# Kernel tuning notes

Hardware: AMD Instinct MI355X
Metric: run time of the kernel (lower is better)

The kernel has to match this reference:

```python
"""Bidirectional hybrid encoder trunk with parallel head groups (Hymba-style).

Each layer: RMSNorm -> ONE combined input projection whose columns are split into
three head groups that all read the same normalised input:
  A: chunked spatial-gating token MLP (gMLP SGU, 8 channel groups, full 128x128 W_s per group)
  B: bidirectional multi-scale retention (RetNet, chunkwise recurrent, 8 heads, one
     scan per direction with its own learned per-head decay), swish output gate
  C: windowed grouped-query attention (16 q heads / 4 kv heads, +-128 tokens,
     learned per-head sink logit), banded 128-query blocks, rotary positions
Group outputs are concatenated and sent through ONE output projection, added to the
residual; then RMSNorm -> squared-ReLU MLP (4*D_MODEL) -> residual add.
A final RMSNorm is applied after the last layer.

Inputs:  x (BATCH, SEQ, D_MODEL) float32, per-layer parameters stacked on a leading DEPTH axis.
Output:  (BATCH, SEQ, D_MODEL).
"""
import jax, jax.numpy as jnp
from jax import lax
import numpy as np

D_MODEL = 4096
BATCH = 4
SEQ = 4096
DEPTH = 2

HEAD_DIM = 128
CHUNK = 128
WINDOW = 128
ROPE_THETA = 10000.0
NORM_EPS = 1e-5
NEG_INF = -1e30
D_FF = 4 * D_MODEL
MIX_WIDTH = D_MODEL
SGU_WIDTH = MIX_WIDTH // 4
RET_WIDTH = MIX_WIDTH // 4
ATT_WIDTH = MIX_WIDTH - SGU_WIDTH - RET_WIDTH
N_SGU_GROUPS = SGU_WIDTH // HEAD_DIM
N_RET_HEADS = RET_WIDTH // HEAD_DIM
N_Q_HEADS = ATT_WIDTH // HEAD_DIM
N_KV_HEADS = N_Q_HEADS // 4
KV_WIDTH = N_KV_HEADS * HEAD_DIM
IN_WIDTHS = (SGU_WIDTH, SGU_WIDTH, RET_WIDTH, RET_WIDTH, RET_WIDTH, RET_WIDTH,
             ATT_WIDTH, KV_WIDTH, KV_WIDTH)
IN_WIDTH = sum(IN_WIDTHS)


def rms_norm(x, g):
    xf = x.astype(jnp.float32)
    y = xf * lax.rsqrt(jnp.mean(xf * xf, axis=-1, keepdims=True) + NORM_EPS)
    return (y * g.astype(jnp.float32)).astype(x.dtype)


def rope_tables(seq, dtype):
    pos = jnp.arange(seq, dtype=jnp.float32)
    inv = ROPE_THETA ** (-jnp.arange(0, HEAD_DIM, 2, dtype=jnp.float32) / HEAD_DIM)
    ang = pos[:, None] * inv[None, :]
    ang = jnp.concatenate([ang, ang], axis=-1)
    return jnp.cos(ang).astype(dtype), jnp.sin(ang).astype(dtype)


def apply_rope(t, cos, sin):
    t1, t2 = jnp.split(t, 2, axis=-1)
    rot = jnp.concatenate([-t2, t1], axis=-1)
    return t * cos[None, :, None, :] + rot * sin[None, :, None, :]


def spatial_gating(u, v, ln_g, ln_b, w_s, b_s):
    """gMLP spatial gating unit over chunks of CHUNK positions.
    u, v: (B, S, SGU_WIDTH); w_s: (G, C, C); b_s: (G, C)."""
    B, S, _ = u.shape
    u = jax.nn.gelu(u, approximate=False)
    v = jax.nn.gelu(v, approximate=False)
    vf = v.astype(jnp.float32)
    mu = jnp.mean(vf, axis=-1, keepdims=True)
    var = jnp.mean(jnp.square(vf - mu), axis=-1, keepdims=True)
    vn = ((vf - mu) * lax.rsqrt(var + NORM_EPS) * ln_g.astype(jnp.float32)
          + ln_b.astype(jnp.float32)).astype(v.dtype)
    vc = vn.reshape(B, S // CHUNK, CHUNK, N_SGU_GROUPS, HEAD_DIM)
    s = jnp.einsum('gij,bnjgd->bnigd', w_s, vc) + b_s.T[None, None, :, :, None]
    return u * s.reshape(B, S, SGU_WIDTH)


def retention_direction(q, k, v, log_gamma, include_diag):
    """Chunkwise-recurrent retention over past positions (m <= n, or m < n).
    q, k, v: (B, S, H, D); log_gamma: (H,) float32, negative."""
    B, S, H, D = q.shape
    N = S // CHUNK
    dt = q.dtype
    qc = q.reshape(B, N, CHUNK, H, D)
    kc = k.reshape(B, N, CHUNK, H, D)
    vc = v.reshape(B, N, CHUNK, H, D)
    idx = jnp.arange(CHUNK, dtype=jnp.float32)
    delta = idx[:, None] - idx[None, :]
    mask = (delta >= 0) if include_diag else (delta > 0)
    decay_in = jnp.where(mask[None],
                         jnp.exp(log_gamma[:, None, None] * jnp.maximum(delta, 0.0)[None]),
                         0.0)
    scores = jnp.einsum('bnihd,bnjhd->bnhij', qc, kc) * decay_in.astype(dt)[None, None]
    inner = jnp.einsum('bnhij,bnjhd->bnihd', scores, vc)
    w_k = jnp.exp(log_gamma[None, :] * (CHUNK - 1 - idx)[:, None]).astype(dt)
    kv = jnp.einsum('bnjhd,bnjhe->nbhde', kc * w_k[None, None, :, :, None], vc)
    kv = kv.astype(jnp.float32)
    chunk_decay = jnp.exp(log_gamma * CHUNK)[None, :, None, None]

    def step(state, kv_n):
        return chunk_decay * state + kv_n, state

    _, prev = lax.scan(step, jnp.zeros((B, H, D, D), jnp.float32), kv)
    w_q = jnp.exp(log_gamma[None, :] * (idx + 1.0)[:, None]).astype(dt)
    cross = jnp.einsum('bnihd,nbhde->bnihe', qc * w_q[None, None, :, :, None], prev.astype(dt))
    return (inner + cross).reshape(B, S, H, D)


def retention_mixer(q, k, v, g, log_decay_raw, cos, sin):
    """Bidirectional multi-scale retention. q,k,v: (B,S,H,D); g: (B,S,RET_WIDTH);
    log_decay_raw: (2, H) -> forward / backward log-decay = -exp(raw)."""
    B, S, H, D = q.shape
    q = apply_rope(q, cos, sin)
    k = apply_rope(k, cos, sin) * (D ** -0.5)
    log_gamma = -jnp.exp(log_decay_raw.astype(jnp.float32))
    fwd = retention_direction(q, k, v, log_gamma[0], True)
    bwd = jnp.flip(retention_direction(jnp.flip(q, 1), jnp.flip(k, 1), jnp.flip(v, 1),
                                       log_gamma[1], False), 1)
    rf = (fwd + bwd).astype(jnp.float32)
    rn = rf * lax.rsqrt(jnp.mean(rf * rf, axis=-1, keepdims=True) + NORM_EPS)
    return jax.nn.silu(g) * rn.reshape(B, S, H * D).astype(g.dtype)


def window_attention(q, k, v, sink, cos, sin):
    """Windowed GQA (|i-j| <= WINDOW) with per-head sink logit, banded blocks.
    q: (B,S,Hq,D); k, v: (B,S,Hkv,D); sink: (Hq,)."""
    B, S, _, D = q.shape
    N = S // CHUNK
    G = N_Q_HEADS // N_KV_HEADS
    q = apply_rope(q, cos, sin) * (D ** -0.5)
    k = apply_rope(k, cos, sin)
    qb = q.reshape(B, N, CHUNK, N_KV_HEADS, G, D)

    def neighbours(t):
        tp = jnp.pad(t, ((0, 0), (CHUNK, CHUNK), (0, 0), (0, 0)))
        tp = tp.reshape(B, N + 2, CHUNK, N_KV_HEADS, D)
        return jnp.concatenate([tp[:, :-2], tp[:, 1:-1], tp[:, 2:]], axis=2)

    kb, vb = neighbours(k), neighbours(v)
    s = jnp.einsum('bnikgd,bnjkd->bnkgij', qb, kb).astype(jnp.float32)
    qi = jnp.arange(CHUNK)
    kj = jnp.arange(3 * CHUNK)
    rel = kj[None, :] - CHUNK - qi[:, None]
    kpos = (jnp.arange(N)[:, None] - 1) * CHUNK + kj[None, :]
    valid = (jnp.abs(rel) <= WINDOW)[None] & ((kpos >= 0) & (kpos < S))[:, None, :]
    s = jnp.where(valid[None, :, None, None], s, NEG_INF)
    sink_f = sink.astype(jnp.float32).reshape(N_KV_HEADS, G)[None, None, :, :, None, None]
    m = jnp.maximum(jnp.max(s, axis=-1, keepdims=True), sink_f)
    p = jnp.exp(s - m)
    p = p / (jnp.sum(p, axis=-1, keepdims=True) + jnp.exp(sink_f - m))
    o = jnp.einsum('bnkgij,bnjkd->bnikgd', p.astype(v.dtype), vb)
    return o.reshape(B, S, ATT_WIDTH)


def hybrid_layer(x, ln_mix_g, w_in, sgu_ln_g, sgu_ln_b, sgu_w, sgu_b, ret_log_decay,
                 attn_sink, w_out, ln_mlp_g, w_up, w_down, cos, sin):
    B, S, _ = x.shape
    h = rms_norm(x, ln_mix_g)
    proj = h @ w_in
    splits = [int(o) for o in np.cumsum(IN_WIDTHS)[:-1]]
    u, v, rq, rk, rv, rg, aq, ak, av = jnp.split(proj, splits, axis=-1)
    a_out = spatial_gating(u, v, sgu_ln_g, sgu_ln_b, sgu_w, sgu_b)
    r_out = retention_mixer(rq.reshape(B, S, N_RET_HEADS, HEAD_DIM),
                            rk.reshape(B, S, N_RET_HEADS, HEAD_DIM),
                            rv.reshape(B, S, N_RET_HEADS, HEAD_DIM),
                            rg, ret_log_decay, cos, sin)
    c_out = window_attention(aq.reshape(B, S, N_Q_HEADS, HEAD_DIM),
                             ak.reshape(B, S, N_KV_HEADS, HEAD_DIM),
                             av.reshape(B, S, N_KV_HEADS, HEAD_DIM),
                             attn_sink, cos, sin)
    x = x + jnp.concatenate([a_out, r_out, c_out], axis=-1) @ w_out
    h = rms_norm(x, ln_mlp_g)
    x = x + jnp.square(jax.nn.relu(h @ w_up)) @ w_down
    return x


def setup_inputs(seed: int = 0) -> dict:
    key = jax.random.key(seed)
    ks = jax.random.split(key, 16)
    f32 = jnp.float32
    nrm = lambda k, shape: jax.random.normal(k, shape, dtype=f32)
    x = nrm(ks[0], (BATCH, SEQ, D_MODEL))
    ln_mix_g = 1.0 + 0.02 * nrm(ks[1], (DEPTH, D_MODEL))
    w_in = nrm(ks[2], (DEPTH, D_MODEL, IN_WIDTH)) * (D_MODEL ** -0.5)
    sgu_ln_g = 1.0 + 0.02 * nrm(ks[3], (DEPTH, SGU_WIDTH))
    sgu_ln_b = 0.02 * nrm(ks[4], (DEPTH, SGU_WIDTH))
    sgu_w = nrm(ks[5], (DEPTH, N_SGU_GROUPS, CHUNK, CHUNK)) * (CHUNK ** -0.5)
    sgu_b = 1.0 + 0.02 * nrm(ks[6], (DEPTH, N_SGU_GROUPS, CHUNK))
    p = 2.0 ** (-5.0 - jnp.arange(N_RET_HEADS, dtype=f32))
    base = jnp.log(-jnp.log1p(-p))
    ret_log_decay = base[None, None, :] + 0.1 * nrm(ks[7], (DEPTH, 2, N_RET_HEADS))
    attn_sink = nrm(ks[8], (DEPTH, N_Q_HEADS))
    w_out = nrm(ks[9], (DEPTH, MIX_WIDTH, D_MODEL)) * (MIX_WIDTH ** -0.5)
    ln_mlp_g = 1.0 + 0.02 * nrm(ks[10], (DEPTH, D_MODEL))
    w_up = nrm(ks[11], (DEPTH, D_MODEL, D_FF)) * (D_MODEL ** -0.5)
    w_down = nrm(ks[12], (DEPTH, D_FF, D_MODEL)) * (D_FF ** -0.5)
    final_norm_g = 1.0 + 0.02 * nrm(ks[13], (D_MODEL,))
    return {"x": x, "ln_mix_g": ln_mix_g, "w_in": w_in, "sgu_ln_g": sgu_ln_g,
            "sgu_ln_b": sgu_ln_b, "sgu_w": sgu_w, "sgu_b": sgu_b,
            "ret_log_decay": ret_log_decay, "attn_sink": attn_sink, "w_out": w_out,
            "ln_mlp_g": ln_mlp_g, "w_up": w_up, "w_down": w_down,
            "final_norm_g": final_norm_g}


def reference(x, ln_mix_g, w_in, sgu_ln_g, sgu_ln_b, sgu_w, sgu_b, ret_log_decay,
              attn_sink, w_out, ln_mlp_g, w_up, w_down, final_norm_g):
    cos, sin = rope_tables(x.shape[1], x.dtype)
    for l in range(DEPTH):
        x = hybrid_layer(x, ln_mix_g[l], w_in[l], sgu_ln_g[l], sgu_ln_b[l], sgu_w[l],
                         sgu_b[l], ret_log_decay[l], attn_sink[l], w_out[l],
                         ln_mlp_g[l], w_up[l], w_down[l], cos, sin)
    return rms_norm(x, final_norm_g)
```

## Files before the change

### kernel.hip

```cpp
#include <hip/hip_runtime.h>
#include <cstdio>
#include <cstdint>
namespace pg8 {
#define PG8_LAS __attribute__((address_space(3)))
typedef unsigned short bf16_t;
typedef short bf16x8 __attribute__((ext_vector_type(8)));
typedef float f32x4 __attribute__((ext_vector_type(4)));
typedef unsigned u32x4 __attribute__((ext_vector_type(4)));
constexpr int BM = 256, BK = 64, HALF = 128, HTB = HALF * BK * 2  , STAGE_BYTES = 8 * HTB, NXCD = 8, WGM = 8;

__host__ __device__ __forceinline__ int lds_byte(int r, int c) { const int st = (r >> 4) * 2 + (c >> 5), rr = r & 15, cc = c & 31, ob = rr * 64 + cc * 2; return st * 1024 + (ob ^ (((ob >> 9) & 1) << 5)); }
__host__ __device__ __forceinline__ void stage_rc(int b, int& R, int& C) { const int st = b / 1024, sb = b % 1024, swz = sb ^ (((sb >> 9) & 1) << 5); R = (st >> 1) * 16 + swz / 64; C = (st & 1) * 32 + (swz % 64) / 2; }
__host__ __device__ __forceinline__ int perm32(int rho) { const int n = rho >> 4, i = rho & 15; return 8 * (i >> 2) + 4 * n + (i & 3); }

struct Unit { int pm, pn; };
struct Gemm { const bf16_t* A; const bf16_t* Bt; int M, N, K, lda, ldb; };

struct StaticOrder {
    int nM, nN, nwg, G, c;
    __host__ __device__ void init(int M, int N, int G_, int c_) { nM = M / BM; nN = N / BM; nwg = nM * nN; G = G_; c = c_; }
    __host__ __device__ bool next(int i, Unit& u) const {
        const long L = (long)i * G + c; if (L >= nwg) return false;
        int wgid = (int)L; { const int q = nwg / NXCD, r = nwg % NXCD, xcd = wgid % NXCD, off = wgid / NXCD; wgid = (xcd < r ? xcd * (q + 1) : r * (q + 1) + (xcd - r) * q) + off; }
        const int nig = WGM * nN, gid = wgid / nig, fm = gid * WGM, gsz = (nM - fm) < WGM ? (nM - fm) : WGM;
        u.pm = fm + ((wgid % nig) % gsz); u.pn = (wgid % nig) / gsz; return true;
    }
    __device__ __forceinline__ void a_ready(const Unit&) const {}
    __device__ __forceinline__ void done(const Unit&) const {}
};

typedef float f32x2c_t __attribute__((ext_vector_type(2))); typedef __bf16 bf16x2c_t __attribute__((ext_vector_type(2)));
__device__ __forceinline__ unsigned cvt_pk_bf16(float lo, float hi) { const f32x2c_t v = {lo, hi}; return __builtin_bit_cast(unsigned, __builtin_convertvector(v, bf16x2c_t)); }
typedef float f32x2 __attribute__((ext_vector_type(2)));
__device__ __forceinline__ f32x2 gelu_pk(f32x2 v) {
    const f32x2 av = __builtin_elementwise_abs(v), d = av * 0.2316418882f + 1.0f;
    f32x2 t; t.x = __builtin_amdgcn_rcpf(d.x); t.y = __builtin_amdgcn_rcpf(d.y);
    f32x2 q = t * 0.5307027145f + (-0.7265760135f); q = q * t + 0.7107068705f; q = q * t + (-0.142248368f); q = q * t + 0.127414796f; q = q * t;
    const f32x2 s = (v * v) * (-0.72134752044f);
    f32x2 e; e.x = __builtin_amdgcn_exp2f(s.x); e.y = __builtin_amdgcn_exp2f(s.y);
    const f32x2 m = v * (q * e), r = v - m;
    f32x2 o; o.x = v.x < 0.f ? m.x : r.x; o.y = v.y < 0.f ? m.y : r.y; return o;
}

#ifndef EPI_NT
#define EPI_NT 0
#endif
#if EPI_NT
#define EPI_STORE16(p, v) __builtin_nontemporal_store((v), (u32x4*)(p))
#else
#define EPI_STORE16(p, v) (*(u32x4*)(p) = (v))
#endif
struct RowScale {
    const PG8_LAS float* tab;
    __device__ __forceinline__ float get(int pm, int rl) const { return tab[((pm >> 4) << 8) + rl]; }
};
struct EpiIn {
    static constexpr bool PERM = true, AFTER_DRAIN = false;
    bf16_t* O; int ldc; RowScale rs; const float* cosT; const float* sinT; float* sgup; int seq;
    __device__ __forceinline__ void operator()(const f32x4 (&acc)[2][2][4][2], const Unit& u, int wr, int wc, int fr, int fq) const {
        const int pn = u.pn, row0 = u.pm * BM + wr * 64 + fr;
        const bool rope = (pn >= 8 && pn < 16) || (pn >= 24 && pn < 34);
        if (rope) {
            const float qs = (pn >= 24 && pn < 32) ? 0.08838834764831845f * 1.4426950408889634f : ((pn >= 12 && pn < 16) ? 0.08838834764831845f : 1.0f);
            const int dp = 32 * (wc & 1) + 8 * fq, colr = pn * BM + 128 * (wc >> 1) + dp;
            f32x4 tc[4];
            { const float* cp = cosT + (size_t)(row0 & (seq - 1)) * 64 + dp; const float* sp = sinT + (size_t)(row0 & (seq - 1)) * 64 + dp;
              tc[0] = *(const f32x4*)cp; tc[1] = *(const f32x4*)(cp + 4); tc[2] = *(const f32x4*)sp; tc[3] = *(const f32x4*)(sp + 4); }
#pragma unroll
            for (int gi = 0; gi < 8; ++gi) { const int ai = gi >> 2, m = gi & 3;
                const int row = row0 + ai * HALF + m * 16; bf16_t* rowp = O + (size_t)row * ldc + colr;
                const f32x4 c0 = tc[0], c1 = tc[1], s0 = tc[2], s1 = tc[3];
                if (gi < 7) { const int rown = row0 + ((gi + 1) >> 2) * HALF + ((gi + 1) & 3) * 16;
                    const float* cp = cosT + (size_t)(rown & (seq - 1)) * 64 + dp; const float* sp = sinT + (size_t)(rown & (seq - 1)) * 64 + dp;
                    tc[0] = *(const f32x4*)cp; tc[1] = *(const f32x4*)(cp + 4); tc[2] = *(const f32x4*)sp; tc[3] = *(const f32x4*)(sp + 4); }
                const float rsc = rs.get(u.pm, wr * 64 + fr + ai * HALF + m * 16) * qs;
                const f32x4 l0 = acc[ai][0][m][0] * rsc, l1 = acc[ai][0][m][1] * rsc, h0 = acc[ai][1][m][0] * rsc, h1 = acc[ai][1][m][1] * rsc;
                const f32x4 ol0 = l0 * c0 - h0 * s0, ol1 = l1 * c1 - h1 * s1, oh0 = h0 * c0 + l0 * s0, oh1 = h1 * c1 + l1 * s1;
                u32x4 wl, wh;
                wl.x = cvt_pk_bf16(ol0[0], ol0[1]); wl.y = cvt_pk_bf16(ol0[2], ol0[3]); wl.z = cvt_pk_bf16(ol1[0], ol1[1]); wl.w = cvt_pk_bf16(ol1[2], ol1[3]);
                wh.x = cvt_pk_bf16(oh0[0], oh0[1]); wh.y = cvt_pk_bf16(oh0[2], oh0[3]); wh.z = cvt_pk_bf16(oh1[0], oh1[1]); wh.w = cvt_pk_bf16(oh1[2], oh1[3]);
                *(u32x4*)(rowp) = wl; *(u32x4*)(rowp + 64) = wh; }
        } else {
            const int col0 = pn * BM + wc * 32 + 8 * fq;
            const bool act = pn < 8, stats = pn >= 4 && pn < 8;
#pragma unroll
            for (int ai = 0; ai < 2; ++ai)
#pragma unroll
                for (int m = 0; m < 4; ++m) { const int row = row0 + ai * HALF + m * 16; bf16_t* rowp = O + (size_t)row * ldc + col0;
                    const float rsc = rs.get(u.pm, wr * 64 + fr + ai * HALF + m * 16);
                    float s = 0.f, ss = 0.f;
#pragma unroll
                    for (int bj = 0; bj < 2; ++bj) { f32x4 v0 = acc[ai][bj][m][0] * rsc, v1 = acc[ai][bj][m][1] * rsc;
                        if (act) { f32x2 a = gelu_pk((f32x2){v0[0], v0[1]}), b = gelu_pk((f32x2){v0[2], v0[3]}), c = gelu_pk((f32x2){v1[0], v1[1]}), d = gelu_pk((f32x2){v1[2], v1[3]});
                            v0 = (f32x4){a.x, a.y, b.x, b.y}; v1 = (f32x4){c.x, c.y, d.x, d.y};
                            s += ((v0[0] + v0[1]) + (v0[2] + v0[3])) + ((v1[0] + v1[1]) + (v1[2] + v1[3]));
                            ss += ((v0[0] * v0[0] + v0[1] * v0[1]) + (v0[2] * v0[2] + v0[3] * v0[3])) + ((v1[0] * v1[0] + v1[1] * v1[1]) + (v1[2] * v1[2] + v1[3] * v1[3])); }
                        u32x4 w; w.x = cvt_pk_bf16(v0[0], v0[1]); w.y = cvt_pk_bf16(v0[2], v0[3]); w.z = cvt_pk_bf16(v1[0], v1[1]); w.w = cvt_pk_bf16(v1[2], v1[3]);
                        *(u32x4*)(rowp + bj * HALF) = w; }
                    if (stats) { s += __shfl_xor(s, 16); ss += __shfl_xor(ss, 16); s += __shfl_xor(s, 32); ss += __shfl_xor(ss, 32);
                        if (fq == 0) *(f32x2*)(sgup + ((size_t)row * 16 + (pn - 4) * 4 + wc) * 2) = (f32x2){s, ss}; } }
        }
    }
};
struct EpiRelu2 {
    static constexpr bool PERM = true, AFTER_DRAIN = false;
    bf16_t* O; int ldc; RowScale rs;
    __device__ __forceinline__ void operator()(const f32x4 (&acc)[2][2][4][2], const Unit& u, int wr, int wc, int fr, int fq) const {
        const int row0 = u.pm * BM + wr * 64 + fr, col0 = u.pn * BM + wc * 32 + 8 * fq;
#pragma unroll
        for (int ai = 0; ai < 2; ++ai)
#pragma unroll
            for (int m = 0; m < 4; ++m) { bf16_t* rowp = O + (size_t)(row0 + ai * HALF + m * 16) * ldc + col0;
                const float rsc = rs.get(u.pm, wr * 64 + fr + ai * HALF + m * 16);
#pragma unroll
                for (int bj = 0; bj < 2; ++bj) { f32x4 v0 = acc[ai][bj][m][0] * rsc, v1 = acc[ai][bj][m][1] * rsc;
                    v0 = __builtin_elementwise_max(v0, (f32x4){0.f, 0.f, 0.f, 0.f}); v1 = __builtin_elementwise_max(v1, (f32x4){0.f, 0.f, 0.f, 0.f}); v0 = v0 * v0; v1 = v1 * v1;
                    u32x4 w; w.x = cvt_pk_bf16(v0[0], v0[1]); w.y = cvt_pk_bf16(v0[2], v0[3]); w.z = cvt_pk_bf16(v1[0], v1[1]); w.w = cvt_pk_bf16(v1[2], v1[3]);
                    EPI_STORE16(rowp + bj * HALF, w); } }
    }
};
struct EpiResB {
    static constexpr bool PERM = true, AFTER_DRAIN = false;
    bf16_t* X; int ldc; float* part;
    __device__ __forceinline__ void operator()(const f32x4 (&acc)[2][2][4][2], const Unit& u, int wr, int wc, int fr, int fq) const {
        const int row0 = u.pm * BM + wr * 64 + fr, col0 = u.pn * BM + wc * 32 + 8 * fq;
        u32x4 nb[2];
        { const bf16_t* rp = X + (size_t)row0 * ldc + col0; nb[0] = *(const u32x4*)(rp); nb[1] = *(const u32x4*)(rp + HALF); }
#pragma unroll
        for (int gi = 0; gi < 8; ++gi) { const int ai = gi >> 2, m = gi & 3;
            const int row = row0 + ai * HALF + m * 16; bf16_t* rowp = X + (size_t)row * ldc + col0;
            u32x4 b[2]; b[0] = nb[0]; b[1] = nb[1];
            if (gi < 7) { const bf16_t* rp = X + (size_t)(row0 + ((gi + 1) >> 2) * HALF + ((gi + 1) & 3) * 16) * ldc + col0; nb[0] = *(const u32x4*)(rp); nb[1] = *(const u32x4*)(rp + HALF); }
            float ss = 0.f;
#pragma unroll
            for (int bj = 0; bj < 2; ++bj) {
                f32x4 v0 = acc[ai][bj][m][0], v1 = acc[ai][bj][m][1];
                v0[0] += __uint_as_float(b[bj].x << 16); v0[1] += __uint_as_float(b[bj].x & 0xffff0000u); v0[2] += __uint_as_float(b[bj].y << 16); v0[3] += __uint_as_float(b[bj].y & 0xffff0000u);
                v1[0] += __uint_as_float(b[bj].z << 16); v1[1] += __uint_as_float(b[bj].z & 0xffff0000u); v1[2] += __uint_as_float(b[bj].w << 16); v1[3] += __uint_as_float(b[bj].w & 0xffff0000u);
                ss += ((v0[0] * v0[0] + v0[1] * v0[1]) + (v0[2] * v0[2] + v0[3] * v0[3])) + ((v1[0] * v1[0] + v1[1] * v1[1]) + (v1[2] * v1[2] + v1[3] * v1[3]));
                u32x4 w; w.x = cvt_pk_bf16(v0[0], v0[1]); w.y = cvt_pk_bf16(v0[2], v0[3]); w.z = cvt_pk_bf16(v1[0], v1[1]); w.w = cvt_pk_bf16(v1[2], v1[3]);
                *(u32x4*)(rowp + bj * HALF) = w; }
            ss += __shfl_xor(ss, 16); ss += __shfl_xor(ss, 32);
            if (fq == 0) part[(size_t)row * 64 + u.pn * 4 + wc] = ss; }
    }
};
struct EpiNone {
    static constexpr bool PERM = true, AFTER_DRAIN = false;
    float* sink;
    __device__ __forceinline__ void operator()(const f32x4 (&acc)[2][2][4][2], const Unit& u, int wr, int wc, int fr, int fq) const {
        f32x4 s = (f32x4){0.f, 0.f, 0.f, 0.f};
#pragma unroll
        for (int ai = 0; ai < 2; ++ai)
#pragma unroll
            for (int bj = 0; bj < 2; ++bj)
#pragma unroll
                for (int m = 0; m < 4; ++m)
#pragma unroll
                    for (int n = 0; n < 2; ++n) s += acc[ai][bj][m][n];
        if (u.pm < 0) sink[threadIdx.x] = (s[0] + s[1]) + (s[2] + s[3]);
    }
};
struct SameTileOrder : StaticOrder {
    __host__ __device__ bool next(int i, Unit& u) const { Unit t; const bool ok = StaticOrder::next(i, t);
#if defined(PROBE_G) && PROBE_G == 4
        u.pm = 0; u.pn = t.pn;
#elif defined(PROBE_G) && PROBE_G == 5
        u.pm = t.pm; u.pn = 0;
#else
        u.pm = 0; u.pn = 0;
#endif
        return ok; }
};
struct BlockOrder {
    int nN, nU, c;
    __host__ __device__ void init(int M, int N, int, int c_) { nN = N / BM; nU = (M / BM) * nN; c = c_; }
    __host__ __device__ int rp0() const { return 4 * ((c & 7) >> 1) + ((c >> 3) & 3); }
    __host__ __device__ bool next(int i, Unit& u) const {
        const int xcd = c & 7, j = c >> 3, L = 256 * i + (8 * (xcd & 1) + (j >> 2)) * 16 + 4 * (xcd >> 1) + (j & 3);
        if (L >= nU) return false;
        const int rb = L / (16 * nN), rem = L - rb * 16 * nN;
        u.pm = 16 * rb + (rem & 15); u.pn = rem >> 4; return true;
    }
    __device__ __forceinline__ void a_ready(const Unit&) const {}
    __device__ __forceinline__ void done(const Unit&) const {}
};
template <class Epi, class Sched, bool ALIGN_EPI = false, bool SP2 = false>
__device__ __forceinline__ void gemm_phase(PG8_LAS unsigned char* lds, const Gemm g, const Sched& S, const Epi& E) {
    int tid = threadIdx.x; asm volatile("" : "+v"(tid));
    const int wid = __builtin_amdgcn_readfirstlane(tid >> 6), lane = tid & 63, wr = wid >> 2, wc = wid & 3, fr = lane & 15, fq = lane >> 4;
    const int K = g.K, nt = K / BK;
    unsigned voffA[2], voffB[2];
#pragma unroll
    for (int i = 0; i < 2; ++i) { int R, C; stage_rc(tid * 16 + i * 8192, R, C); const int Rb = Epi::PERM ? ((R & ~31) + perm32(R & 31)) : R;
        voffA[i] = (unsigned)(R * g.lda + C) * 2u; voffB[i] = (unsigned)(Rb * g.ldb + C) * 2u; }
    const size_t kstep = (size_t)(BK * 2);
    const size_t hstepA = (size_t)HALF * g.lda * 2, hstepB = (size_t)HALF * g.ldb * 2;
    const size_t tstepA = 2 * hstepA, tstepB = 2 * hstepB;
    const unsigned ldsw = (unsigned)wid * 1024u;
    const int aoff = lds_byte(wr * 64 + fr, fq * 8), boff = lds_byte(wc * 32 + fr, fq * 8);
#define PG8_SA(b, h) (((b) * 2 + (h)) * HTB)
#define PG8_SB(b, h) ((4 + (b) * 2 + (h)) * HTB)
#define PG8_STAGE(bufoff, gbase, voff) do { _Pragma("unroll") for (int _i = 0; _i < 2; ++_i) \
        __builtin_amdgcn_global_load_lds((const unsigned*)((const char*)(gbase) + (voff)[_i]), (PG8_LAS unsigned*)(lds + (bufoff) + ldsw + _i * 8192), 16, 0, 0); } while (0)
#define PG8_LDA(dst, b, h) do { _Pragma("unroll") for (int m = 0; m < 4; ++m) _Pragma("unroll") for (int k = 0; k < 2; ++k) dst[m][k] = *(const PG8_LAS bf16x8*)(lds + PG8_SA(b, h) + aoff + m * 2048 + k * 1024); } while (0)
#define PG8_LDB(dst, b, h) do { _Pragma("unroll") for (int n = 0; n < 2; ++n) _Pragma("unroll") for (int k = 0; k < 2; ++k) dst[n][k] = *(const PG8_LAS bf16x8*)(lds + PG8_SB(b, h) + boff + n * 2048 + k * 1024); } while (0)
#define PG8_MMA(ai, bj, At, Bt) do { __builtin_amdgcn_s_setprio(1); _Pragma("unroll") for (int m = 0; m < 4; ++m) _Pragma("unroll") for (int n = 0; n < 2; ++n) _Pragma("unroll") for (int k = 0; k < 2; ++k) \
        acc[ai][bj][m][n] = __builtin_amdgcn_mfma_f32_16x16x32_bf16(Bt[n][k], At[m][k], acc[ai][bj][m][n], 0, 0, 0); __builtin_amdgcn_s_setprio(0); } while (0)
#define PG8_WAIT_V(n) asm volatile("s_waitcnt vmcnt(" #n ")" ::: "memory")
#define PG8_WAIT_L(n) asm volatile("s_waitcnt lgkmcnt(" #n ")" ::: "memory")
#define PG8_BAR __builtin_amdgcn_s_barrier()
#define PG8_SCHED __builtin_amdgcn_sched_barrier(0)
    Unit cur, nxt; int ui = 0;
    if (!S.next(0, cur)) return;
    f32x4 acc[2][2][4][2];
#pragma unroll
    for (int a = 0; a < 2; ++a)
#pragma unroll
        for (int b = 0; b < 2; ++b)
#pragma unroll
            for (int m = 0; m < 4; ++m)
#pragma unroll
                for (int n = 0; n < 2; ++n) acc[a][b][m][n] = (f32x4){0.f, 0.f, 0.f, 0.f};
    bf16x8 At[4][2], B0[2][2], B1[2][2];
    const char* cA = (const char*)g.A + (size_t)cur.pm * tstepA; const char* cB = (const char*)g.Bt + (size_t)cur.pn * tstepB;
    S.a_ready(cur);
    if constexpr (SP2) {
        PG8_STAGE(PG8_SB(0, 0), cB, voffB); PG8_STAGE(PG8_SB(0, 1), cB + hstepB, voffB); PG8_STAGE(PG8_SA(0, 0), cA, voffA); PG8_STAGE(PG8_SA(0, 1), cA + hstepA, voffA);
        if (wr == 1) PG8_BAR;
        PG8_WAIT_V(2); PG8_BAR;
        PG8_STAGE(PG8_SB(1, 0), cB + kstep, voffB); PG8_STAGE(PG8_SA(1, 0), cA + kstep, voffA); PG8_STAGE(PG8_SB(1, 1), cB + hstepB + kstep, voffB);
        PG8_WAIT_V(6); PG8_BAR;
    } else {
        PG8_STAGE(PG8_SB(0, 0), cB, voffB); PG8_STAGE(PG8_SA(0, 0), cA, voffA); PG8_STAGE(PG8_SB(0, 1), cB + hstepB, voffB); PG8_STAGE(PG8_SA(0, 1), cA + hstepA, voffA);
        if (wr == 1) PG8_BAR;
        PG8_WAIT_V(4); PG8_BAR;
        PG8_STAGE(PG8_SB(1, 0), cB + kstep, voffB); PG8_STAGE(PG8_SA(1, 0), cA + kstep, voffA); PG8_STAGE(PG8_SB(1, 1), cB + hstepB + kstep, voffB);
        PG8_WAIT_V(6); PG8_BAR;
    }
    for (;;) {
        const bool has_next = S.next(ui + 1, nxt);
        const char* nA = has_next ? (const char*)g.A + (size_t)nxt.pm * tstepA : cA; const char* nB = has_next ? (const char*)g.Bt + (size_t)nxt.pn * tstepB : cB;
        for (int t = 0; t < nt; t += 2) {
            const bool last = (t == nt - 2);
            const char* a1 = cA + (size_t)(t + 1) * kstep;
            const char* a2 = last ? nA : cA + (size_t)(t + 2) * kstep; const char* b2 = last ? nB : cB + (size_t)(t + 2) * kstep;
            const char* a3 = a2 + kstep; const char* b3 = b2 + kstep;
            if (last && has_next) S.a_ready(nxt);
            if constexpr (SP2) {
            PG8_LDB(B0, 0, 0); PG8_LDB(B1, 0, 1); PG8_SCHED; PG8_LDA(At, 0, 0); PG8_STAGE(PG8_SA(1, 1), a1 + hstepA, voffA);
            PG8_WAIT_V(8); PG8_WAIT_L(0); PG8_BAR; PG8_MMA(0, 0, At, B0); PG8_MMA(0, 1, At, B1); PG8_BAR; PG8_SCHED;
            PG8_LDA(At, 0, 1); PG8_STAGE(PG8_SB(0, 0), b2, voffB); PG8_STAGE(PG8_SB(0, 1), b2 + hstepB, voffB); PG8_STAGE(PG8_SA(0, 0), a2, voffA);
            PG8_WAIT_V(8); PG8_WAIT_L(0); PG8_BAR; PG8_MMA(1, 0, At, B0); PG8_MMA(1, 1, At, B1); PG8_BAR; PG8_SCHED;
            PG8_LDB(B0, 1, 0); PG8_LDB(B1, 1, 1); PG8_SCHED; PG8_LDA(At, 1, 0); PG8_STAGE(PG8_SA(0, 1), a2 + hstepA, voffA);
            PG8_WAIT_V(8); PG8_WAIT_L(0); PG8_BAR; PG8_MMA(0, 0, At, B0); PG8_MMA(0, 1, At, B1); PG8_BAR; PG8_SCHED;
            PG8_LDA(At, 1, 1); PG8_STAGE(PG8_SB(1, 0), b3, voffB); PG8_STAGE(PG8_SB(1, 1), b3 + hstepB, voffB); PG8_STAGE(PG8_SA(1, 0), a3, voffA);
            PG8_WAIT_V(8); PG8_WAIT_L(0); PG8_BAR; PG8_MMA(1, 0, At, B0); PG8_MMA(1, 1, At, B1); PG8_BAR; PG8_SCHED;
            } else {
            PG8_LDB(B0, 0, 0); PG8_SCHED; PG8_LDA(At, 0, 0); PG8_STAGE(PG8_SA(1, 1), a1 + hstepA, voffA);
            PG8_WAIT_L(8); PG8_BAR; PG8_WAIT_L(0); PG8_MMA(0, 0, At, B0); PG8_BAR; PG8_SCHED;
            PG8_LDB(B1, 0, 1); PG8_STAGE(PG8_SB(0, 0), b2, voffB);
            PG8_BAR; PG8_WAIT_L(0); PG8_MMA(0, 1, At, B1); PG8_BAR;
            PG8_LDA(At, 0, 1); PG8_STAGE(PG8_SA(0, 0), a2, voffA);
            PG8_BAR; PG8_WAIT_L(0); PG8_MMA(1, 0, At, B0); PG8_BAR; PG8_SCHED;
            PG8_STAGE(PG8_SB(0, 1), b2 + hstepB, voffB);
            PG8_WAIT_V(6); PG8_BAR; PG8_MMA(1, 1, At, B1); PG8_BAR;
            PG8_LDB(B0, 1, 0); PG8_SCHED; PG8_LDA(At, 1, 0); PG8_STAGE(PG8_SA(0, 1), a2 + hstepA, voffA);
            PG8_WAIT_L(8); PG8_BAR; PG8_WAIT_L(0); PG8_MMA(0, 0, At, B0); PG8_BAR; PG8_SCHED;
            PG8_LDB(B1, 1, 1); PG8_STAGE(PG8_SB(1, 0), b3, voffB);
            PG8_BAR; PG8_WAIT_L(0); PG8_MMA(0, 1, At, B1); PG8_BAR;
            PG8_LDA(At, 1, 1); PG8_STAGE(PG8_SA(1, 0), a3, voffA);
            PG8_BAR; PG8_WAIT_L(0); PG8_MMA(1, 0, At, B0); PG8_BAR; PG8_SCHED;
            PG8_STAGE(PG8_SB(1, 1), b3 + hstepB, voffB);
            PG8_WAIT_V(6); PG8_BAR; PG8_MMA(1, 1, At, B1); PG8_BAR;
            }
        }
        if constexpr (ALIGN_EPI) { if (wr == 0) PG8_BAR; }
        if constexpr (!Epi::AFTER_DRAIN) { E(acc, cur, wr, wc, fr, fq); S.done(cur); }
        if (!has_next) break;
#pragma unroll
        for (int a = 0; a < 2; ++a)
#pragma unroll
            for (int b = 0; b < 2; ++b)
#pragma unroll
                for (int m = 0; m < 4; ++m)
#pragma unroll
                    for (int n = 0; n < 2; ++n) acc[a][b][m][n] = (f32x4){0.f, 0.f, 0.f, 0.f};
        cur = nxt; cA = nA; cB = nB; ++ui;
        if constexpr (ALIGN_EPI) { if (wr == 1) PG8_BAR; }
    }
    PG8_WAIT_V(0);
    if constexpr (!ALIGN_EPI) { if (wr == 0) PG8_BAR; }
    PG8_BAR;
    if constexpr (Epi::AFTER_DRAIN) { E.fused(acc, cur, wr, wc, fr, fq, lds, wid, lane); S.done(cur); }
#undef PG8_SA
#undef PG8_SB
#undef PG8_STAGE
#undef PG8_LDA
#undef PG8_LDB
#undef PG8_MMA
#undef PG8_WAIT_V
#undef PG8_WAIT_L
#undef PG8_BAR
#undef PG8_SCHED
}
}
constexpr int BATCH = 4, SEQ = 4096, DM = 4096, DEPTH = 2, HDIM = 128, CHUNK = 128, NCH = SEQ / CHUNK;
constexpr int M = BATCH * SEQ;
constexpr int DFF = 4 * DM;
#ifndef PITCH_PAD
#define PITCH_PAD 64
#endif
constexpr int LDH = DFF + PITCH_PAD;
constexpr int INW = 9216;
constexpr int C_U = 0, C_V = 1024, C_RQ = 2048, C_RK = 3072, C_RV = 4096, C_RG = 5120, C_AQ = 6144, C_AK = 8192, C_AV = 8704;
constexpr int MIX_A = 0, MIX_R = 1024, MIX_C = 2048;
constexpr int NRH = 8, NQH = 16, NSG = 8;
constexpr float NORM_EPS = 1e-5f;
constexpr float QK_SCALE = 0.08838834764831845f;
constexpr float LOG2E = 1.4426950408889634f;

constexpr size_t MiB = 1u << 20;
constexpr size_t WS_CTL = 0, CTL_ZERO_BYTES = 1 * MiB;
constexpr size_t WS_COS = 1 * MiB, WS_SIN = 2 * MiB;
constexpr size_t WS_WIN = 4 * MiB;
constexpr size_t WS_WOUT = WS_WIN + 144 * MiB;
constexpr size_t WS_WUP = WS_WOUT + 64 * MiB;
constexpr size_t WS_WDN = WS_WUP + 256 * MiB;
constexpr size_t WS_H = WS_WDN + 260 * MiB;
constexpr size_t WS_PROJ = WS_H + 128 * MiB;
constexpr size_t WS_MIX = WS_PROJ + 288 * MiB;
constexpr size_t WS_HID = WS_MIX + 128 * MiB;
constexpr size_t WS_ST = WS_HID;
constexpr size_t WS_RSA = WS_HID + 520 * MiB;
constexpr size_t WS_RSB = WS_RSA + 4 * MiB;
constexpr size_t WS_SGUP = WS_RSB + 4 * MiB;
constexpr size_t WS_END = WS_SGUP + 2 * MiB;
static_assert(WS_END == 1802 * MiB && (size_t)M * LDH * 2 <= 520 * MiB && (size_t)DEPTH * DM * LDH * 2 <= 260 * MiB, "ws map");
constexpr int CW_BAR = 4096;
constexpr int CW_Q = 16384;

constexpr int RSTD_OFF = 131072;
constexpr int RING_BYTES = 139264;
constexpr int LDSCTL_OFF = RING_BYTES, MISC_OFF = LDSCTL_OFF + 320;
constexpr int LDS_BYTES = 147456;
constexpr int NWAVES = 8;

#define GAS __attribute__((address_space(1)))
#define LAS __attribute__((address_space(3)))
typedef unsigned short bf16;
typedef unsigned v4u __attribute__((ext_vector_type(4)));
typedef unsigned v2u __attribute__((ext_vector_type(2)));
typedef float f32x4 __attribute__((ext_vector_type(4)));
typedef short bf16x8 __attribute__((ext_vector_type(8)));
typedef short s16x4 __attribute__((ext_vector_type(4)));
typedef LAS unsigned char* ldsp;
#define LDS_WAIT() asm volatile("s_waitcnt lgkmcnt(0)" ::: "memory")
#define VM_WAIT() asm volatile("s_waitcnt vmcnt(0)" ::: "memory")
using pg8::cvt_pk_bf16;
__device__ __forceinline__ float bf_lo(unsigned w) { return __uint_as_float(w << 16); }
__device__ __forceinline__ float bf_hi(unsigned w) { return __uint_as_float(w & 0xffff0000u); }

#define XB_TMO      128
#define XB_XCNT(j)  (256  + 64 * (j))
#define XB_XSUB(j)  (1280 + 64 * (j))
#define XB_XGEN(j)  (2304 + 64 * (j))
#define XB_TOP      3328
#define XB_TOPGEN   3392
#define XCD_BAR_WORDS 3456
#define XB_SPIN_CAP (1u << 18)

__device__ __forceinline__ unsigned xb_ld(unsigned* p)              { return __hip_atomic_load(p, __ATOMIC_RELAXED, __HIP_MEMORY_SCOPE_AGENT); }
__device__ __forceinline__ unsigned xb_add(unsigned* p, unsigned v) { return __hip_atomic_fetch_add(p, v, __ATOMIC_RELAXED, __HIP_MEMORY_SCOPE_AGENT); }
__device__ __forceinline__ unsigned xb_xcc_id() { return (unsigned)__builtin_amdgcn_s_getreg((3 << 11) | 20) & 0xFu; }
#define XB_SPIN(cond, bar) do { unsigned _sp = 0; while (cond) { __builtin_amdgcn_s_sleep(1); \
    if ((++_sp & 255u) == 0u) { if (xb_ld(&(bar)[XB_TMO])) break; if (_sp > XB_SPIN_CAP) { atomicAdd(&(bar)[XB_TMO], 1u); break; } } } } while (0)

struct XcdBarrier {
    unsigned* bar; unsigned x;
    volatile LAS unsigned* st;
};

__device__ __forceinline__ XcdBarrier xcd_barrier_post(unsigned* bar, volatile LAS unsigned* st) {
    XcdBarrier b; b.bar = bar; b.x = xb_xcc_id(); b.st = st;
    if (threadIdx.x == 0) (void)xb_add(&bar[XB_XCNT(b.x)], 1u);
    return b;
}
__device__ __forceinline__ void xcd_barrier_complete(unsigned* bar, unsigned x, unsigned& nloc, unsigned& nx) {
    const unsigned G = gridDim.x * gridDim.y * gridDim.z;
    unsigned sum, cnt, mine, sp = 0u;
    for (;;) {
        sum = 0u; cnt = 0u; mine = 0u;
#pragma unroll
        for (unsigned j = 0; j < 16; ++j) { const unsigned c = xb_ld(&bar[XB_XCNT(j)]); sum += c; cnt += (c > 0u) ? 1u : 0u; mine = (j == x) ? c : mine; }
        if (sum == G) break;
        __builtin_amdgcn_s_sleep(1);
        if ((++sp & 255u) == 0u) { if (xb_ld(&bar[XB_TMO])) break; if (sp > XB_SPIN_CAP) { atomicAdd(&bar[XB_TMO], 1u); break; } }
    }
    nloc = mine > 0u ? mine : 1u; nx = cnt > 0u ? cnt : 1u;
}

__device__ __forceinline__ void xcd_barrier(const XcdBarrier& b) {
    asm volatile("s_waitcnt vmcnt(0)" ::: "memory");
    __syncthreads();
    if (threadIdx.x == 0) {
        unsigned* bar = b.bar;
        __builtin_amdgcn_s_waitcnt(0);
        unsigned nloc = b.st[0], nx = b.st[1];
        if (nloc == 0u) { xcd_barrier_complete(bar, b.x, nloc, nx); b.st[0] = nloc; b.st[1] = nx; }
        const unsigned old = xb_add(&bar[XB_XSUB(b.x)], 1u);
        const unsigned gen = old / nloc;
        if (old + 1u == (gen + 1u) * nloc) {
            __builtin_amdgcn_fence(__ATOMIC_RELEASE, "agent");
            asm volatile("s_waitcnt vmcnt(0)" ::: "memory");
            const unsigned og = xb_add(&bar[XB_TOP], 1u);
            const unsigned tg = og / nx;
            if (og + 1u == (tg + 1u) * nx) xb_add(&bar[XB_TOPGEN], 1u);
            else XB_SPIN(xb_ld(&bar[XB_TOPGEN]) == tg, bar);
            __builtin_amdgcn_fence(__ATOMIC_ACQUIRE, "agent");
            xb_add(&bar[XB_XGEN(b.x)], 1u);
            asm volatile("s_waitcnt vmcnt(0)" ::: "memory");
        } else {
            XB_SPIN(xb_ld(&bar[XB_XGEN(b.x)]) == gen, bar);
            __builtin_amdgcn_fence(__ATOMIC_ACQUIRE, "agent");
            asm volatile("s_waitcnt vmcnt(0)" ::: "memory");
        }
    }
    __syncthreads();
}
constexpr unsigned TP = 272u, TILE_BYTES = 128u * TP;
__device__ __forceinline__ unsigned offb(unsigned row, unsigned ch) { return TP * row + 16u * ch; }
__device__ __forceinline__ bf16x8 frag_row(ldsp rb, int idx, int ks) { return *(const LAS bf16x8*)(rb + 16u * TP * idx + 64u * ks); }
__device__ __forceinline__ bf16x8 frag_tr(ldsp tb, int idx, int ks) {
    const s16x4 lo = __builtin_bit_cast(s16x4, __builtin_amdgcn_ds_read_tr16_b64_v4i16((LAS s16x4*)(tb + 32u * TP * ks + 32u * idx)));
    const s16x4 hi = __builtin_bit_cast(s16x4, __builtin_amdgcn_ds_read_tr16_b64_v4i16((LAS s16x4*)(tb + 32u * TP * ks + 4u * TP + 32u * idx)));
    return (bf16x8){lo[0], lo[1], lo[2], lo[3], hi[0], hi[1], hi[2], hi[3]};
}
__device__ __forceinline__ ldsp row_base(ldsp T, int lane) { return T + TP * (unsigned)(lane & 15) + 16u * (unsigned)(lane >> 4); }
__device__ __forceinline__ ldsp tr_base(ldsp T, int lane) { return T + TP * (8u * (unsigned)(lane >> 4) + (((unsigned)lane & 15u) >> 2)) + 8u * ((unsigned)lane & 3u); }
template <bool A_TR, bool B_TR>
__device__ __forceinline__ void mm128(f32x4 (&acc)[8], ldsp TA, ldsp TB, int w, int lane) {
    const ldsp ab = A_TR ? tr_base(TA, lane) + 32u * w : row_base(TA, lane) + 16u * TP * w;
    const ldsp bb = B_TR ? tr_base(TB, lane) : row_base(TB, lane);
#pragma unroll
    for (int ks = 0; ks < 4; ++ks) {
        const bf16x8 a = A_TR ? frag_tr(ab, 0, ks) : frag_row(ab, 0, ks);
#pragma unroll
        for (int c = 0; c < 8; ++c) {
            const bf16x8 b = B_TR ? frag_tr(bb, c, ks) : frag_row(bb, c, ks);
            acc[c] = __builtin_amdgcn_mfma_f32_16x16x32_bf16(b, a, acc[c], 0, 0, 0);
        }
    }
}
__device__ __forceinline__ void zero8(f32x4 (&a)[8]) {
#pragma unroll
    for (int c = 0; c < 8; ++c) a[c] = (f32x4){0.f, 0.f, 0.f, 0.f};
}
struct TileRegs { v4u v[4]; };
__device__ __forceinline__ void tile_fetch(TileRegs& t, const bf16* src, size_t ld, int tid) {
#pragma unroll
    for (int i = 0; i < 4; ++i) { const int ck = tid + 512 * i, r = ck >> 4, ch = ck & 15; t.v[i] = *(const v4u*)(src + (size_t)r * ld + 8 * ch); }
}
__device__ __forceinline__ void tile_put(ldsp T, const TileRegs& t, int tid) {
#pragma unroll
    for (int i = 0; i < 4; ++i) { const int ck = tid + 512 * i, r = ck >> 4, ch = ck & 15; *(LAS v4u*)(T + offb(r, ch)) = t.v[i]; }
}
__device__ __forceinline__ void tile_put_scaled(ldsp T, const TileRegs& t, float l2, float a0, float a1, int tid) {
#pragma unroll
    for (int i = 0; i < 4; ++i) { const int ck = tid + 512 * i, r = ck >> 4, ch = ck & 15;
        const float sc = __builtin_amdgcn_exp2f(l2 * (a0 + a1 * (float)r));
        v4u o;
#pragma unroll
        for (int k = 0; k < 4; ++k) o[k] = cvt_pk_bf16(bf_lo(t.v[i][k]) * sc, bf_hi(t.v[i][k]) * sc);
        *(LAS v4u*)(T + offb(r, ch)) = o; }
}
__device__ __forceinline__ void tile_put_frag(ldsp T, const TileRegs& t, int tid) {
#pragma unroll
    for (int i = 0; i < 4; ++i) { const int q = tid + 512 * i; *(LAS v4u*)(T + offb(16 * (q >> 8) + (q & 15), (q >> 4) & 15)) = t.v[i]; }
}
__device__ __forceinline__ void load_tile(ldsp T, const bf16* src, size_t ld, int tid) { TileRegs t; tile_fetch(t, src, ld, tid); tile_put(T, t, tid); }
__device__ __forceinline__ void store_acc_tile(ldsp T, const f32x4 (&a)[8], int w, int lane) {
    const unsigned fr = lane & 15, fq = lane >> 4, row = 16u * w + fr;
#pragma unroll
    for (int c = 0; c < 8; ++c) { v2u v; v[0] = cvt_pk_bf16(a[c][0], a[c][1]); v[1] = cvt_pk_bf16(a[c][2], a[c][3]);
        *(LAS v2u*)(T + offb(row, 2u * c + (fq >> 1)) + 8u * (fq & 1)) = v; }
}
__device__ __forceinline__ float wave_sum(float v) {
#pragma unroll
    for (int o = 1; o < 64; o <<= 1) v += __shfl_xor(v, o);
    return v;
}

__host__ __device__ __forceinline__ bool win_rope_tile(int t) { return (t >= 8 && t < 16) || (t >= 24 && t < 34); }
__host__ __device__ __forceinline__ int win_phys_col(int n) { if (!win_rope_tile(n >> 8)) return n; const int cl = n & 255; return (n & ~255) | (cl & 63) | ((cl & 64) << 1) | ((cl & 128) >> 1); }
template <bool PERMUTE>
__device__ __forceinline__ void cvt_tile64(const float* W, int K, int N, bf16* WT, int ldo, const float* gk, LAS float* scr, int tile, int lane) {
    const int nblk = N >> 6, kb = tile / nblk, nb = tile - kb * nblk, k0 = 64 * kb, n0 = 64 * nb;
    const int lk = lane >> 4, ln = (lane & 15) * 4;
#pragma unroll
    for (int hh = 0; hh < 2; ++hh) {
        f32x4 v[8];
#pragma unroll
        for (int i = 0; i < 8; ++i) v[i] = *(const f32x4*)(W + (size_t)(k0 + 32 * hh + 4 * i + lk) * N + n0 + ln);
#pragma unroll
        for (int i = 0; i < 8; ++i) { const int kk = 32 * hh + 4 * i + lk; const float g = gk ? gk[k0 + kk] : 1.0f; LAS float* d = scr + kk * 65 + ln;
            d[0] = v[i][0] * g; d[1] = v[i][1] * g; d[2] = v[i][2] * g; d[3] = v[i][3] * g; }
    }
    LDS_WAIT(); asm volatile("" ::: "memory");
    const int kc = lane & 7, nrow0 = PERMUTE ? win_phys_col(n0) : n0;
#pragma unroll
    for (int j = 0; j < 8; ++j) { const int n = (lane >> 3) + 8 * j; const LAS float* s = scr + (8 * kc) * 65 + n;
        v4u o; o[0] = cvt_pk_bf16(s[0 * 65], s[1 * 65]); o[1] = cvt_pk_bf16(s[2 * 65], s[3 * 65]); o[2] = cvt_pk_bf16(s[4 * 65], s[5 * 65]); o[3] = cvt_pk_bf16(s[6 * 65], s[7 * 65]);
        *(v4u*)(WT + (size_t)(nrow0 + n) * ldo + k0 + 8 * kc) = o; }
    LDS_WAIT(); asm volatile("" ::: "memory");
}
struct CvtCtx { const float* w_in; const float* w_out; const float* w_up; const float* w_down; const float* g_mix; const float* g_mlp; bf16* WinT; bf16* WoutT; bf16* WupT; bf16* WdnT; };
constexpr int CVT_IN = (DM / 64) * (INW / 64) / 8, CVT_OUT = (DM / 64) * (DM / 64) / 8, CVT_UP = (DM / 64) * (DFF / 64) / 8, CVT_DN = (DFF / 64) * (DM / 64) / 8;
__host__ __device__ constexpr int cvt_batch_items(int batch) { return batch == 0 ? CVT_OUT + CVT_UP + CVT_DN + CVT_IN : CVT_OUT + CVT_UP + CVT_DN; }
__device__ __forceinline__ void cvt_item(const CvtCtx& c, int batch, int wi, LAS float* scr, int wave, int lane) {
    const int l = batch;
    if (wi < CVT_OUT) { cvt_tile64<false>(c.w_out + (size_t)l * DM * DM, DM, DM, c.WoutT + (size_t)l * DM * DM, DM, nullptr, scr, 8 * wi + wave, lane); return; } wi -= CVT_OUT;
    if (wi < CVT_UP) { cvt_tile64<false>(c.w_up + (size_t)l * DM * DFF, DM, DFF, c.WupT + (size_t)l * DFF * DM, DM, c.g_mlp + l * DM, scr, 8 * wi + wave, lane); return; } wi -= CVT_UP;
    if (wi < CVT_DN) { cvt_tile64<false>(c.w_down + (size_t)l * DFF * DM, DFF, DM, c.WdnT + (size_t)l * DM * LDH, LDH, nullptr, scr, 8 * wi + wave, lane); return; } wi -= CVT_DN;
    cvt_tile64<true>(c.w_in + (size_t)1 * DM * INW, DM, INW, c.WinT + (size_t)1 * INW * DM, DM, c.g_mix + 1 * DM, scr, 8 * wi + wave, lane);
}
struct KArgs { const float* in[14]; float* out; unsigned char* ws; int ph_lo, ph_hi; };
__device__ __forceinline__ void cvt_step(int batch, int& ci, int nmax, ldsp lds, int tid, int hi = 1 << 30) {
    const int total = cvt_batch_items(batch) < hi ? cvt_batch_items(batch) : hi;
    if (nmax <= 0 || ci >= total) return;
    const int lane = tid & 63, wave = __builtin_amdgcn_readfirstlane(tid >> 6);
    LAS float* scr = (LAS float*)(lds + wave * 16640);
    const __attribute__((address_space(4))) KArgs* ka = (const __attribute__((address_space(4))) KArgs*)__builtin_amdgcn_kernarg_segment_ptr();
    asm volatile("" : "+s"(ka));
    unsigned char* ws = ka->ws;
    const CvtCtx c{ka->in[2], ka->in[9], ka->in[11], ka->in[12], ka->in[1], ka->in[10], (bf16*)(ws + WS_WIN), (bf16*)(ws + WS_WOUT), (bf16*)(ws + WS_WUP), (bf16*)(ws + WS_WDN)};
    __syncthreads();
    for (int r = 0; r < nmax && ci < total; ++r, ci += 256) cvt_item(c, batch, ci, scr, wave, lane);
    __syncthreads();
}

struct AttnItem { int hq, n, b, kh, jb0, jb1; size_t row0; };
__device__ __forceinline__ AttnItem attn_decode(int unit) {
    AttnItem a; a.hq = unit & 15; a.n = (unit >> 4) & 31; a.b = unit >> 9; a.kh = a.hq >> 2;
    a.jb0 = a.n > 0 ? a.n - 1 : 0; a.jb1 = a.n < NCH - 1 ? a.n + 1 : NCH - 1; a.row0 = (size_t)a.b * SEQ + (size_t)a.n * CHUNK; return a;
}
__device__ __forceinline__ void attn_queue(ldsp lds, const bf16* proj, bf16* mix, const float* sink, unsigned* qw, volatile LAS int* qslot, int nitems, int tid) {
    const int lane = tid & 63, w = __builtin_amdgcn_readfirstlane(tid >> 6), fr = lane & 15, fq = lane >> 4;
    const ldsp TK = lds, TV = lds + TILE_BYTES, TPp = lds + 2 * TILE_BYTES;
    const int i = 16 * w + fr;
    const ldsp kb = row_base(TK, lane), pb = row_base(TPp, lane) + 16u * TP * w, vb = tr_base(TV, lane);
    __syncthreads();
    if (tid == 0) *qslot = (int)__hip_atomic_fetch_add(qw, 1u, __ATOMIC_RELAXED, __HIP_MEMORY_SCOPE_AGENT);
    __syncthreads();
    int item = *qslot;
    bf16x8 qf[4]; TileRegs rk, rv;
    if (item < nitems) { const AttnItem a = attn_decode(item);
        const bf16* qrow = proj + (a.row0 + i) * INW + C_AQ + a.hq * HDIM + 8 * fq;
#pragma unroll
        for (int ks = 0; ks < 4; ++ks) qf[ks] = *(const bf16x8*)(qrow + 32 * ks);
        const bf16* kv0 = proj + ((size_t)a.b * SEQ + (size_t)a.jb0 * CHUNK) * INW + a.kh * HDIM; tile_fetch(rk, kv0 + C_AK, INW, tid); tile_fetch(rv, kv0 + C_AV, INW, tid); }
    while (item < nitems) {
        const AttnItem a = attn_decode(item);
        int nxt = 0; if (tid == 0) nxt = (int)__hip_atomic_fetch_add(qw, 1u, __ATOMIC_RELAXED, __HIP_MEMORY_SCOPE_AGENT);
        float mrun = sink[a.hq] * LOG2E, lrun = 1.0f;
        f32x4 O[8]; zero8(O);
        int item_next = nitems;
        for (int jb = a.jb0; jb <= a.jb1; ++jb) {
            __syncthreads();
            tile_put(TK, rk, tid); tile_put(TV, rv, tid);
            if (jb == a.jb1) item_next = *qslot;
            __syncthreads();
            if (jb < a.jb1) { const bf16* kv1 = proj + ((size_t)a.b * SEQ + (size_t)(jb + 1) * CHUNK) * INW + a.kh * HDIM; tile_fetch(rk, kv1 + C_AK, INW, tid); tile_fetch(rv, kv1 + C_AV, INW, tid); }
            const int rel = jb - a.n;
            const bool h0 = rel <= 0 ? (rel == 0 || w <= 3) : true, h1 = rel >= 0 ? (rel == 0 || w >= 4) : true;
            f32x4 S[8]; zero8(S);
            if (h0) {
#pragma unroll
                for (int ks = 0; ks < 4; ++ks)
#pragma unroll
                    for (int c = 0; c < 4; ++c) S[c] = __builtin_amdgcn_mfma_f32_16x16x32_bf16(frag_row(kb, c, ks), qf[ks], S[c], 0, 0, 0); }
            if (h1) {
#pragma unroll
                for (int ks = 0; ks < 4; ++ks)
#pragma unroll
                    for (int c = 4; c < 8; ++c) S[c] = __builtin_amdgcn_mfma_f32_16x16x32_bf16(frag_row(kb, c, ks), qf[ks], S[c], 0, 0, 0); }
            if (jb == a.jb0 && tid == 0) *qslot = nxt;
            if (jb == a.jb1 && item_next < nitems) {
                const AttnItem an = attn_decode(item_next);
                const bf16* qrow = proj + (an.row0 + i) * INW + C_AQ + an.hq * HDIM + 8 * fq;
#pragma unroll
                for (int ks = 0; ks < 4; ++ks) qf[ks] = *(const bf16x8*)(qrow + 32 * ks);
                const bf16* kv0 = proj + ((size_t)an.b * SEQ + (size_t)an.jb0 * CHUNK) * INW + an.kh * HDIM; tile_fetch(rk, kv0 + C_AK, INW, tid); tile_fetch(rv, kv0 + C_AV, INW, tid); }
            float mx = -1e30f;
#pragma unroll
            for (int c = 0; c < 8; ++c) {
                if (rel != 0 && c == w) {
#pragma unroll
                    for (int j = 0; j < 4; ++j) { const int col = 16 * c + 4 * fq + j; const bool valid = rel < 0 ? (col >= i) : (col <= i);
                        const float s = valid ? S[c][j] : -1e30f; S[c][j] = s; mx = fmaxf(mx, s); }
                } else if (rel == 0 || (rel < 0 ? c > w : c < w)) {
                    mx = fmaxf(fmaxf(mx, fmaxf(S[c][0], S[c][1])), fmaxf(S[c][2], S[c][3])); } }
            mx = fmaxf(mx, __shfl_xor(mx, 16)); mx = fmaxf(mx, __shfl_xor(mx, 32));
            const float mnew = fmaxf(mrun, mx), alpha = __builtin_amdgcn_exp2f(mrun - mnew);
            float rs = 0.f;
#pragma unroll
            for (int c = 0; c < 8; ++c) {
                if (rel == 0 || (rel < 0 ? c >= w : c <= w)) {
#pragma unroll
                    for (int j = 0; j < 4; ++j) { const float p = __builtin_amdgcn_exp2f(S[c][j] - mnew); S[c][j] = p; rs += p; }
                } else S[c] = (f32x4){0.f, 0.f, 0.f, 0.f}; }
            rs += __shfl_xor(rs, 16); rs += __shfl_xor(rs, 32);
            lrun = lrun * alpha + rs; mrun = mnew;
#pragma unroll
            for (int c = 0; c < 8; ++c) O[c] = O[c] * alpha;
            store_acc_tile(TPp, S, w, lane);
            LDS_WAIT();
            if (h0) {
#pragma unroll
                for (int ks = 0; ks < 2; ++ks) { const bf16x8 pa = frag_row(pb, 0, ks);
#pragma unroll
                    for (int c = 0; c < 8; ++c) O[c] = __builtin_amdgcn_mfma_f32_16x16x32_bf16(frag_tr(vb, c, ks), pa, O[c], 0, 0, 0); } }
            if (h1) {
#pragma unroll
                for (int ks = 2; ks < 4; ++ks) { const bf16x8 pa = frag_row(pb, 0, ks);
#pragma unroll
                    for (int c = 0; c < 8; ++c) O[c] = __builtin_amdgcn_mfma_f32_16x16x32_bf16(frag_tr(vb, c, ks), pa, O[c], 0, 0, 0); } }
        }
        const float inv = 1.0f / lrun;
#pragma unroll
        for (int c = 0; c < 8; ++c) O[c] = O[c] * inv;
        store_acc_tile(TPp, O, w, lane);
        LDS_WAIT();
        bf16* obase = mix + (a.row0 + 16 * w) * DM + MIX_C + a.hq * HDIM;
#pragma unroll
        for (int k = 0; k < 4; ++k) { const int q = lane + 64 * k, r = q >> 4, ch = q & 15;
            *(v4u*)(obase + (size_t)r * DM + 8 * ch) = *(const LAS v4u*)(TPp + offb(16 * w + r, ch)); }
        item = item_next;
    }
}

struct SguRegs { f32x4 ws[8]; TileRegs rv; f32x4 sp[2]; };
__device__ __forceinline__ void sgu_fetch(SguRegs& R, const bf16* proj, const float* sgup, const float* w_s, int unit, int tid) {
    const int g = unit & 7, n = (unit >> 3) & 31, b = unit >> 8;
    const size_t row0 = (size_t)b * SEQ + (size_t)n * CHUNK;
    const float* ws = w_s + (size_t)g * CHUNK * CHUNK;
#pragma unroll
    for (int i = 0; i < 4; ++i) { const int ck = tid + 512 * i, r = ck >> 4, ch = ck & 15; R.ws[2 * i] = *(const f32x4*)(ws + r * 128 + 8 * ch); R.ws[2 * i + 1] = *(const f32x4*)(ws + r * 128 + 8 * ch + 4); }
    tile_fetch(R.rv, proj + row0 * INW + C_V + g * HDIM, INW, tid);
    const f32x4* p = (const f32x4*)(sgup + ((row0 + (tid >> 2)) * 16 + 4 * (tid & 3)) * 2); R.sp[0] = p[0]; R.sp[1] = p[1];
}
__device__ __forceinline__ void sgu_queue(ldsp lds, const bf16* proj, bf16* mix, const float* sgup, const float* ln_g, const float* ln_b, const float* w_s, const float* b_s,
                                          unsigned* qw, volatile LAS int* qslot, int nitems, int tid) {
    const int lane = tid & 63, w = __builtin_amdgcn_readfirstlane(tid >> 6), fr = lane & 15;
    const ldsp TA = lds, TB = lds + TILE_BYTES;
    LAS float* stat = (LAS float*)(lds + 3 * TILE_BYTES);
    __syncthreads();
    if (tid == 0) *qslot = (int)__hip_atomic_fetch_add(qw, 1u, __ATOMIC_RELAXED, __HIP_MEMORY_SCOPE_AGENT);
    __syncthreads();
    int item = *qslot;
    SguRegs R;
    if (item < nitems) sgu_fetch(R, proj, sgup, w_s, item, tid);
    while (item < nitems) {
        const int g = item & 7, n = (item >> 3) & 31, b = item >> 8;
        const size_t row0 = (size_t)b * SEQ + (size_t)n * CHUNK;
        int nxt = 0; if (tid == 0) nxt = (int)__hip_atomic_fetch_add(qw, 1u, __ATOMIC_RELAXED, __HIP_MEMORY_SCOPE_AGENT);
        __syncthreads();
        { const int tok = tid >> 2, q = tid & 3;
          float s = (R.sp[0][0] + R.sp[0][2]) + (R.sp[1][0] + R.sp[1][2]), ss = (R.sp[0][1] + R.sp[0][3]) + (R.sp[1][1] + R.sp[1][3]);
          s += __shfl_xor(s, 1); ss += __shfl_xor(ss, 1); s += __shfl_xor(s, 2); ss += __shfl_xor(ss, 2);
          const float mean = s * (1.f / 1024.f), var = fmaxf(ss * (1.f / 1024.f) - mean * mean, 0.f);
          if (q == 0) { stat[2 * tok] = mean; stat[2 * tok + 1] = rsqrtf(var + NORM_EPS); } }
#pragma unroll
        for (int i = 0; i < 4; ++i) { const int ck = tid + 512 * i, r = ck >> 4, ch = ck & 15;
            const f32x4 x = R.ws[2 * i], y = R.ws[2 * i + 1];
            v4u v; v[0] = cvt_pk_bf16(x[0], x[1]); v[1] = cvt_pk_bf16(x[2], x[3]); v[2] = cvt_pk_bf16(y[0], y[1]); v[3] = cvt_pk_bf16(y[2], y[3]);
            *(LAS v4u*)(TA + offb(r, ch)) = v; }
        __syncthreads();
#pragma unroll
        for (int i = 0; i < 4; ++i) { const int ck = tid + 512 * i, r = ck >> 4, ch = ck & 15;
            const v4u v = R.rv.v[i];
            const float mean = stat[2 * r], rstd = stat[2 * r + 1];
            const f32x4 g0 = *(const f32x4*)(ln_g + g * HDIM + 8 * ch), g1 = *(const f32x4*)(ln_g + g * HDIM + 8 * ch + 4);
            const f32x4 b0 = *(const f32x4*)(ln_b + g * HDIM + 8 * ch), b1 = *(const f32x4*)(ln_b + g * HDIM + 8 * ch + 4);
            v4u o;
            o[0] = cvt_pk_bf16((bf_lo(v[0]) - mean) * rstd * g0[0] + b0[0], (bf_hi(v[0]) - mean) * rstd * g0[1] + b0[1]);
            o[1] = cvt_pk_bf16((bf_lo(v[1]) - mean) * rstd * g0[2] + b0[2], (bf_hi(v[1]) - mean) * rstd * g0[3] + b0[3]);
            o[2] = cvt_pk_bf16((bf_lo(v[2]) - mean) * rstd * g1[0] + b1[0], (bf_hi(v[2]) - mean) * rstd * g1[1] + b1[1]);
            o[3] = cvt_pk_bf16((bf_lo(v[3]) - mean) * rstd * g1[2] + b1[2], (bf_hi(v[3]) - mean) * rstd * g1[3] + b1[3]);
            *(LAS v4u*)(TB + offb(r, ch)) = o; }
        if (tid == 0) *qslot = nxt;
        const bf16* ubase = proj + (row0 + 16 * w) * INW + C_U + g * HDIM;
        v4u ur[4];
#pragma unroll
        for (int k = 0; k < 4; ++k) { const int q = lane + 64 * k; ur[k] = *(const v4u*)(ubase + (size_t)(q >> 4) * INW + 8 * (q & 15)); }
        const float bs = b_s[g * CHUNK + 16 * w + fr];
        __syncthreads();
        const int item_next = *qslot;
        if (item_next < nitems) sgu_fetch(R, proj, sgup, w_s, item_next, tid);
        f32x4 acc[8]; zero8(acc);
        mm128<false, true>(acc, TA, TB, w, lane);
#pragma unroll
        for (int c = 0; c < 8; ++c) acc[c] = acc[c] + bs;
        store_acc_tile(TA, acc, w, lane);
        LDS_WAIT();
        bf16* obase = mix + (row0 + 16 * w) * DM + MIX_A + g * HDIM;
#pragma unroll
        for (int k = 0; k < 4; ++k) { const int q = lane + 64 * k, r = q >> 4, ch = q & 15;
            const v4u s = *(const LAS v4u*)(TA + offb(16 * w + r, ch)), u = ur[k];
            v4u o;
#pragma unroll
            for (int e = 0; e < 4; ++e) o[e] = cvt_pk_bf16(bf_lo(u[e]) * bf_lo(s[e]), bf_hi(u[e]) * bf_hi(s[e]));
            *(v4u*)(obase + (size_t)r * DM + 8 * ch) = o; }
        item = item_next;
    }
}

__device__ __forceinline__ void ret_chain(ldsp lds, const bf16* proj, bf16* st, const float* ldr, int item, int tid) {
    const int lane = tid & 63, w = __builtin_amdgcn_readfirstlane(tid >> 6), fr = lane & 15, fq = lane >> 4;
    const int h = item & 7, b = (item >> 3) & 3, dir = item >> 5;
    const float l2 = -__expf(ldr[dir * NRH + h]) * LOG2E, cd = __builtin_amdgcn_exp2f(l2 * (float)CHUNK);
    const float a0 = dir ? 0.f : 127.f, a1 = dir ? 1.f : -1.f;
    const int n0 = dir ? NCH - 1 : 0, step = dir ? -1 : 1;
    const bf16* src = proj + (size_t)b * SEQ * INW + h * HDIM;
    bf16* stp = st + (((size_t)dir * BATCH + b) * NRH + h) * (size_t)NCH * (HDIM * HDIM) + (size_t)((16 * w + (fq >> 1)) * 16 + fr) * 8 + 4 * (fq & 1);
    TileRegs rvA, rkA, rvB, rkB;
    tile_fetch(rvA, src + (size_t)n0 * CHUNK * INW + C_RV, INW, tid); tile_fetch(rkA, src + (size_t)n0 * CHUNK * INW + C_RK, INW, tid);
    tile_fetch(rvB, src + (size_t)(n0 + step) * CHUNK * INW + C_RV, INW, tid); tile_fetch(rkB, src + (size_t)(n0 + step) * CHUNK * INW + C_RK, INW, tid);
    __syncthreads();
    tile_put(lds, rvA, tid); tile_put_scaled(lds + TILE_BYTES, rkA, l2, a0, a1, tid);
    __syncthreads();
    f32x4 acc[8]; zero8(acc);
#define CHAIN_STEP(T, RVF, RKF, RVW, RKW) do { const int t_ = (T), n = n0 + step * t_, cur = t_ & 1; \
        const ldsp TV = lds + (cur ? 2 * TILE_BYTES : 0), TKW = TV + TILE_BYTES, TVn = lds + (cur ? 0 : 2 * TILE_BYTES), TKWn = TVn + TILE_BYTES; \
        if (t_ + 2 < NCH) { const size_t o_ = (size_t)(n + 2 * step) * CHUNK * INW; tile_fetch(RVF, src + o_ + C_RV, INW, tid); tile_fetch(RKF, src + o_ + C_RK, INW, tid); } \
        bf16* o = stp + (size_t)n * (HDIM * HDIM); \
        _Pragma("unroll") for (int c = 0; c < 8; ++c) { v2u v; v[0] = cvt_pk_bf16(acc[c][0], acc[c][1]); v[1] = cvt_pk_bf16(acc[c][2], acc[c][3]); *(v2u*)(o + 256 * c) = v; } \
        if (t_ + 1 < NCH) { \
            _Pragma("unroll") for (int c = 0; c < 8; ++c) acc[c] = acc[c] * cd; \
            mm128<true, true>(acc, TV, TKW, w, lane); \
            tile_put(TVn, RVW, tid); tile_put_scaled(TKWn, RKW, l2, a0, a1, tid); } \
        __syncthreads(); } while (0)
    for (int t = 0; t < NCH; t += 2) {
        CHAIN_STEP(t, rvA, rkA, rvB, rkB);
        CHAIN_STEP(t + 1, rvB, rkB, rvA, rkA);
    }
#undef CHAIN_STEP
}

__device__ __forceinline__ void retout_unit(ldsp lds, const bf16* proj, const bf16* st, bf16* mix, const float* ldr, int unit, int tid) {
    const int lane = tid & 63, w = __builtin_amdgcn_readfirstlane(tid >> 6), fr = lane & 15, fq = lane >> 4;
    const int h = unit & 7, n = (unit >> 3) & 31, b = unit >> 8;
    const ldsp TQ = lds, TK = lds + TILE_BYTES, TV = lds + 2 * TILE_BYTES, TS = lds + 3 * TILE_BYTES;
    const size_t row0 = (size_t)b * SEQ + (size_t)n * CHUNK;
    const float l2f = -__expf(ldr[h]) * LOG2E, l2b = -__expf(ldr[NRH + h]) * LOG2E;
    const bf16* stf = st + ((((size_t)0 * BATCH + b) * NRH + h) * NCH + n) * (size_t)(HDIM * HDIM);
    const bf16* stb = st + ((((size_t)1 * BATCH + b) * NRH + h) * NCH + n) * (size_t)(HDIM * HDIM);
    TileRegs r0, r1, r2, r3;
    tile_fetch(r0, proj + row0 * INW + C_RQ + h * HDIM, INW, tid); tile_fetch(r1, proj + row0 * INW + C_RK + h * HDIM, INW, tid);
    tile_fetch(r2, proj + row0 * INW + C_RV + h * HDIM, INW, tid); tile_fetch(r3, stf, HDIM, tid);
    __syncthreads();
    tile_put(TQ, r0, tid); tile_put(TK, r1, tid); tile_put(TV, r2, tid); tile_put_frag(TS, r3, tid);
    tile_fetch(r3, stb, HDIM, tid);
    __syncthreads();
    const int i = 16 * w + fr;
    f32x4 P[8]; zero8(P);
    mm128<false, false>(P, TQ, TK, w, lane);
#pragma unroll
    for (int c = 0; c < 8; ++c)
#pragma unroll
        for (int j = 0; j < 4; ++j) { const int dl = i - (16 * c + 4 * fq + j);
            P[c][j] *= __builtin_amdgcn_exp2f(dl >= 0 ? l2f * (float)dl : l2b * (float)(-dl)); }
    f32x4 accF[8]; zero8(accF);
    mm128<false, false>(accF, TQ, TS, w, lane);
    __syncthreads();
    store_acc_tile(TK, P, w, lane);
    tile_put_frag(TS, r3, tid);
    __syncthreads();
    f32x4 acc[8]; zero8(acc);
    mm128<false, false>(acc, TQ, TS, w, lane);
    const float wf = __builtin_amdgcn_exp2f(l2f * (float)(i + 1)), wb = __builtin_amdgcn_exp2f(l2b * (float)(CHUNK - i));
#pragma unroll
    for (int c = 0; c < 8; ++c) acc[c] = acc[c] * wb + accF[c] * wf;
    mm128<false, true>(acc, TK, TV, w, lane);
    float ss = 0.f;
#pragma unroll
    for (int c = 0; c < 8; ++c) ss += (acc[c][0] * acc[c][0] + acc[c][1] * acc[c][1]) + (acc[c][2] * acc[c][2] + acc[c][3] * acc[c][3]);
    ss += __shfl_xor(ss, 16); ss += __shfl_xor(ss, 32);
    const float rn = rsqrtf(ss * (1.f / 128.f) + NORM_EPS);
#pragma unroll
    for (int c = 0; c < 8; ++c) acc[c] = acc[c] * rn;
    store_acc_tile(TK, acc, w, lane);
    LDS_WAIT();
    const bf16* gbase = proj + (row0 + 16 * w) * INW + C_RG + h * HDIM;
    bf16* obase = mix + (row0 + 16 * w) * DM + MIX_R + h * HDIM;
#pragma unroll
    for (int k = 0; k < 4; ++k) { const int q = lane + 64 * k, r = q >> 4, ch = q & 15;
        const v4u s = *(const LAS v4u*)(TK + offb(16 * w + r, ch)), gw = *(const v4u*)(gbase + (size_t)r * INW + 8 * ch);
        v4u o;
#pragma unroll
        for (int e = 0; e < 4; ++e) { const float g0 = bf_lo(gw[e]), g1 = bf_hi(gw[e]);
            o[e] = cvt_pk_bf16(g0 / (1.f + __expf(-g0)) * bf_lo(s[e]), g1 / (1.f + __expf(-g1)) * bf_hi(s[e])); }
        *(v4u*)(obase + (size_t)r * DM + 8 * ch) = o; }
}

__device__ __forceinline__ void cvt_rows_bf16(const float* x, bf16* out, float* part, int gw, int ngw, int lane) {
    for (int m = gw; m < M; m += ngw) {
        const f32x4* xr = (const f32x4*)(x + (size_t)m * DM) + lane;
        v2u* o = (v2u*)(out + (size_t)m * DM) + lane;
        float ss = 0.f;
#pragma unroll
        for (int j = 0; j < 16; ++j) { const f32x4 v = xr[64 * j]; ss += (v[0] * v[0] + v[1] * v[1]) + (v[2] * v[2] + v[3] * v[3]);
            v2u ov; ov[0] = cvt_pk_bf16(v[0], v[1]); ov[1] = cvt_pk_bf16(v[2], v[3]); o[64 * j] = ov; }
        ss = wave_sum(ss);
        part[(size_t)m * 64 + lane] = (lane == 0) ? ss : 0.f;
    }
}
__device__ __forceinline__ void final_norm(const bf16* x, float* out, const float* g, const float* part, int gw, int ngw, int lane) {
    for (int m = gw; m < M; m += ngw) {
        const float rstd = 1.0f / sqrtf(wave_sum(part[(size_t)m * 64 + lane]) * (1.f / DM) + NORM_EPS);
        const v4u* xr = (const v4u*)(x + (size_t)m * DM) + lane;
        f32x4* o = (f32x4*)(out + (size_t)m * DM) + 2 * lane;
#pragma unroll
        for (int j = 0; j < 8; ++j) { const v4u v = xr[64 * j];
            const f32x4 g0 = *((const f32x4*)g + 128 * j + 2 * lane), g1 = *((const f32x4*)g + 128 * j + 2 * lane + 1);
            o[128 * j] = (f32x4){bf_lo(v[0]), bf_hi(v[0]), bf_lo(v[1]), bf_hi(v[1])} * rstd * g0;
            o[128 * j + 1] = (f32x4){bf_lo(v[2]), bf_hi(v[2]), bf_lo(v[3]), bf_hi(v[3])} * rstd * g1; }
    }
}
__device__ __forceinline__ void build_rstd(LAS float* tab, const float* part, int pm, int tid) {
    const f32x4* p = (const f32x4*)(part + ((size_t)pm * 256 + (tid >> 1)) * 64 + (tid & 1) * 32); float s = 0.f;
#pragma unroll
    for (int k = 0; k < 8; ++k) { const f32x4 v = p[k]; s += (v[0] + v[1]) + (v[2] + v[3]); }
    s += __shfl_xor(s, 1);
    if ((tid & 1) == 0) tab[tid >> 1] = 1.0f / sqrtf(s * (1.f / DM) + NORM_EPS);
    __syncthreads();
}
template <bool PERMUTE>
__device__ __forceinline__ void transpose_item(const float* W, int K, int N, bf16* WT, const float* gk, LAS float* scr, int item, int lane) {
    const int nblk = N / 32, kb = item / nblk, nb = item % nblk, k0 = 64 * kb, n0 = 32 * nb;
#pragma unroll 8
    for (int i = 0; i < 32; ++i) { const int kk = 2 * i + (lane >> 5); scr[kk * 33 + (lane & 31)] = W[(size_t)(k0 + kk) * N + n0 + (lane & 31)] * (gk ? gk[k0 + kk] : 1.0f); }
    LDS_WAIT(); asm volatile("" ::: "memory");
    const int c = lane & 7;
#pragma unroll
    for (int j = 0; j < 4; ++j) { const int n = (lane >> 3) + 8 * j; const LAS float* s = scr + (8 * c) * 33 + n;
        v4u o; o[0] = cvt_pk_bf16(s[0 * 33], s[1 * 33]); o[1] = cvt_pk_bf16(s[2 * 33], s[3 * 33]); o[2] = cvt_pk_bf16(s[4 * 33], s[5 * 33]); o[3] = cvt_pk_bf16(s[6 * 33], s[7 * 33]);
        *(v4u*)(WT + (size_t)((PERMUTE ? win_phys_col(n0) : n0) + n) * K + k0 + 8 * c) = o; }
    LDS_WAIT(); asm volatile("" ::: "memory");
}
#ifndef MK_MULTI
#define MK_MULTI 0
#endif
#ifndef GEMM_SP2
#define GEMM_SP2 true
#endif
#ifndef GEMM_ALIGN
#define GEMM_ALIGN true
#endif
#ifndef ORDER4K
#define ORDER4K BlockOrder
#endif
#ifndef CVT_ALL_IN_P0
#define CVT_ALL_IN_P0 0
#endif
#ifndef CVT_PER_ITEM
#define CVT_PER_ITEM 0
#endif
#ifndef CVT_STAGGER
#define CVT_STAGGER 1
#endif
__host__ __device__ constexpr int cvt_slot_lo(int s) { return s == 0 ? 0 : s == 1 ? 1440 : s == 2 ? 2880 : 4608; }
__host__ __device__ constexpr int cvt_slot_hi(int s) { return s == 0 ? 1440 : s == 1 ? 2880 : s == 2 ? 4608 : 5760; }
constexpr int NPH = 1 + 9 * DEPTH;
#ifndef PROBE_REP_GEMM
#define PROBE_REP_GEMM 0
#endif
#ifndef PROBE_REP_MIX
#define PROBE_REP_MIX 0
#endif
#ifndef PROBE_REP_CVT
#define PROBE_REP_CVT 0
#endif
constexpr size_t WS_DUMMY = WS_END;
struct Args { const float* in[14]; float* out; unsigned char* ws; int ph_lo, ph_hi; };
__global__ void __launch_bounds__(NWAVES * 64, 2) hybrid_fwd(Args args) {
    extern __shared__ __attribute__((aligned(16))) unsigned char lds_raw[];
    const ldsp lds = (ldsp)lds_raw;
    volatile LAS unsigned* MISC = (volatile LAS unsigned*)(lds + MISC_OFF);
    const int tid = threadIdx.x;
    const int G = gridDim.x, bx = blockIdx.x;
    const int ngw = G * NWAVES;
    unsigned char* ws = args.ws;
    unsigned* ctl = (unsigned*)(ws + WS_CTL);
    const float* x_in = args.in[0]; const float* ln_mix_g = args.in[1]; const float* w_in = args.in[2]; const float* sgu_ln_g = args.in[3]; const float* sgu_ln_b = args.in[4];
    const float* sgu_w = args.in[5]; const float* sgu_b = args.in[6]; const float* ret_ld = args.in[7]; const float* attn_sink = args.in[8]; const float* w_out = args.in[9];
    const float* ln_mlp_g = args.in[10]; const float* w_up = args.in[11]; const float* w_down = args.in[12]; const float* final_g = args.in[13];
    float* out = args.out;
    float* cosT = (float*)(ws + WS_COS); float* sinT = (float*)(ws + WS_SIN);
    bf16* WinT = (bf16*)(ws + WS_WIN); bf16* WoutT = (bf16*)(ws + WS_WOUT); bf16* WupT = (bf16*)(ws + WS_WUP); bf16* WdnT = (bf16*)(ws + WS_WDN);
    bf16* Hb = (bf16*)(ws + WS_H); bf16* PROJ = (bf16*)(ws + WS_PROJ); bf16* MIX = (bf16*)(ws + WS_MIX); bf16* HID = (bf16*)(ws + WS_HID);
    bf16* ST = (bf16*)(ws + WS_ST); float* SGUP = (float*)(ws + WS_SGUP);
    float* RSA = (float*)(ws + WS_RSA); float* RSB = (float*)(ws + WS_RSB);
    LAS float* rstd_tab = (LAS float*)(lds + RSTD_OFF);

    for (int u = tid; u < (LDS_BYTES - LDSCTL_OFF) / 4; u += NWAVES * 64) ((LAS unsigned*)(lds + LDSCTL_OFF))[u] = 0u;
    __syncthreads();
#if !MK_MULTI
    XcdBarrier bar = xcd_barrier_post(ctl + CW_BAR, MISC + 8);
#if defined(PROBE_BAR2)
#define GRID_BAR() do { xcd_barrier(bar); xcd_barrier(bar); xcd_barrier(bar); } while (0)
#else
#define GRID_BAR() xcd_barrier(bar)
#endif
#else
#define GRID_BAR() do {} while (0)
#endif
    const int lo = args.ph_lo, hi = args.ph_hi;
#ifndef MK_ONLY
#define MK_ONLY -1
#endif
#ifndef MK_SUB
#define MK_SUB -1
#endif
#define SUB(k) (MK_SUB < 0 || MK_SUB == (k))
#define SITE(k) (MK_ONLY < 0 || MK_ONLY == (k))
#define IN(k) (lo <= (k) && (k) < hi)
#define CVT_SLOT(S, WHEN_ODD) do { if (CVT_STAGGER && !CVT_ALL_IN_P0 && ((bx & 1) != 0) == (WHEN_ODD)) { int tq = threadIdx.x; asm volatile("" : "+v"(tq)); int ci_ = cvt_slot_lo(S) + bx; cvt_step(l, ci_, 1 << 30, lds, tq, cvt_slot_hi(S)); } } while (0)
#define FRESH_TID() int tz = threadIdx.x; asm volatile("" : "+v"(tz)); const int lz = tz & 63, wz = __builtin_amdgcn_readfirstlane(tz >> 6), gwz = bx * NWAVES + wz; (void)lz; (void)gwz

    if (SITE(0) && IN(0)) {
        FRESH_TID();
        LAS float* scr64 = (LAS float*)(lds + wz * 16640);
        for (int wi = bx; wi < CVT_IN; wi += G) cvt_tile64<true>(w_in, DM, INW, WinT, DM, ln_mix_g, scr64, 8 * wi + wz, lz);
#if CVT_ALL_IN_P0
        { int ci0 = bx, ci1 = bx; cvt_step(0, ci0, 1 << 30, lds, tz); cvt_step(1, ci1, 1 << 30, lds, tz); }
#endif
        for (int e = bx * (NWAVES * 64) + tz; e < SEQ * 64; e += G * NWAVES * 64) { const int pos = e >> 6, i2 = e & 63;
            const float inv = powf(10000.0f, -(float)(2 * i2) / 128.0f), ang = (float)pos * inv;
            cosT[e] = cosf(ang); sinT[e] = sinf(ang); }
        cvt_rows_bf16(x_in, Hb, RSA, gwz, ngw, lz);
        GRID_BAR();
    }
#if defined(PROBE_BARS)
    if (IN(0)) { for (int i = 0; i < PROBE_BARS; ++i) GRID_BAR(); }
#endif
#if defined(PROBE_G)
    if (IN(0)) {
        pg8::Gemm g{Hb, WupT, M, DFF, DM, DM, DM};
#if PROBE_G == 2 || PROBE_G == 4 || PROBE_G == 5
        pg8::SameTileOrder S; S.init(M, DFF, G, bx);
#else
        pg8::StaticOrder S; S.init(M, DFF, G, bx);
#endif
        { FRESH_TID(); build_rstd(rstd_tab, RSA, 0, tz); }
#if PROBE_G == 3
        pg8::EpiNone E{(float*)HID};
        pg8::gemm_phase<pg8::EpiNone, decltype(S), GEMM_ALIGN, GEMM_SP2>(lds, g, S, E);
#else
        pg8::EpiRelu2 E{HID, LDH, pg8::RowScale{rstd_tab}};
        pg8::gemm_phase<pg8::EpiRelu2, decltype(S), GEMM_ALIGN, GEMM_SP2>(lds, g, S, E);
#endif
        GRID_BAR();
    }
#endif
    for (int l = 0; l < DEPTH; ++l) {
        const int p0 = 1 + 9 * l;
        for (int rep = 0; rep < 1 + (PROBE_REP_GEMM & 1); ++rep)
        if (SITE(1) && IN(p0 + 0)) {
            CVT_SLOT(0, true);
            pg8::Gemm g{Hb, WinT + (size_t)l * INW * DM, M, INW, DM, DM, DM}; pg8::StaticOrder S; S.init(M, INW, G, bx);
            { pg8::Unit u0; S.next(0, u0); FRESH_TID(); build_rstd(rstd_tab + 256 * (u0.pm >> 4), RSA, u0.pm, tz); }
            pg8::EpiIn E{PROJ, INW, pg8::RowScale{rstd_tab}, cosT, sinT, SGUP, SEQ};
            pg8::gemm_phase<pg8::EpiIn, pg8::StaticOrder, GEMM_ALIGN, GEMM_SP2>(lds, g, S, E);
            CVT_SLOT(0, false);
            GRID_BAR();
        }
        for (int rep = 0; rep < 1 + PROBE_REP_MIX; ++rep) {
        if (SITE(2) && IN(p0 + 1)) {
            FRESH_TID();
            volatile LAS int* qslot = (volatile LAS int*)(lds + MISC_OFF + 64);
#define RUN_QUEUE(QI, NITEMS, CALL) do { unsigned* qw = ctl + CW_Q + 64 * (3 * l + (QI)) + 64 * 6 * rep; __syncthreads(); \
                if (tz == 0) *qslot = (int)__hip_atomic_fetch_add(qw, 1u, __ATOMIC_RELAXED, __HIP_MEMORY_SCOPE_AGENT); __syncthreads(); int item = *qslot; \
                while (item < (NITEMS)) { int nxt = 0; if (tz == 0) nxt = (int)__hip_atomic_fetch_add(qw, 1u, __ATOMIC_RELAXED, __HIP_MEMORY_SCOPE_AGENT); \
                    CALL; __syncthreads(); if (tz == 0) *qslot = nxt; __syncthreads(); item = *qslot; } } while (0)
#if defined(PROBE_MIXPART)
#if PROBE_MIXPART == 1
            RUN_QUEUE((20 - 2 * l), 64, ret_chain(lds, PROJ, ST, ret_ld + l * 2 * NRH, item, tz));
#elif PROBE_MIXPART == 2
            attn_queue(lds, PROJ, MIX, attn_sink + l * NQH, ctl + CW_Q + 64 * (20 - 2 * l), qslot, 2048, tz);
#elif PROBE_MIXPART == 3
            sgu_queue(lds, PROJ, MIX, SGUP, sgu_ln_g + l * 1024, sgu_ln_b + l * 1024, sgu_w + (size_t)l * NSG * CHUNK * CHUNK, sgu_b + l * NSG * CHUNK, ctl + CW_Q + 64 * (20 - 2 * l), qslot, 1024, tz);
#endif
            __syncthreads(); GRID_BAR();
#endif
            RUN_QUEUE(0, 64, ret_chain(lds, PROJ, ST, ret_ld + l * 2 * NRH, item, tz));


            attn_queue(lds, PROJ, MIX, attn_sink + l * NQH, ctl + CW_Q + 64 * (3 * l + 1) + 64 * 6 * rep, qslot, 2048, tz);
            sgu_queue(lds, PROJ, MIX, SGUP, sgu_ln_g + l * 1024, sgu_ln_b + l * 1024, sgu_w + (size_t)l * NSG * CHUNK * CHUNK, sgu_b + l * NSG * CHUNK, ctl + CW_Q + 64 * (3 * l + 2) + 64 * 6 * rep, qslot, 1024, tz);
#undef RUN_QUEUE
            GRID_BAR();
        }
        if (SITE(4) && IN(p0 + 3)) {
            FRESH_TID();
#if defined(PROBE_MIXPART) && PROBE_MIXPART == 4
            for (int u = bx; u < 1024; u += G) retout_unit(lds, PROJ, ST, MIX, ret_ld + l * 2 * NRH, u, tz);
            __syncthreads(); GRID_BAR();
#endif
            for (int u = bx; u < 1024; u += G) retout_unit(lds, PROJ, ST, MIX, ret_ld + l * 2 * NRH, u, tz);
            __syncthreads();
            GRID_BAR();
        }
        }
        if (SITE(5) && IN(p0 + 4)) {
            CVT_SLOT(1, true);
            pg8::Gemm g{MIX, WoutT + (size_t)l * DM * DM, M, DM, DM, DM, DM}; pg8::ORDER4K S; S.init(M, DM, G, bx);
            pg8::EpiResB E{Hb, DM, RSB};
            pg8::gemm_phase<pg8::EpiResB, pg8::ORDER4K, GEMM_ALIGN, GEMM_SP2>(lds, g, S, E);
            CVT_SLOT(1, false);
            GRID_BAR();
        }
        for (int rep = 0; rep < 1 + ((PROBE_REP_GEMM >> 1) & 1); ++rep)
        if (SITE(7) && IN(p0 + 6)) {
            CVT_SLOT(2, true);
            pg8::Gemm g{Hb, WupT + (size_t)l * DFF * DM, M, DFF, DM, DM, DM}; pg8::StaticOrder S; S.init(M, DFF, G, bx);
            { pg8::Unit u0; S.next(0, u0); FRESH_TID(); build_rstd(rstd_tab + 256 * (u0.pm >> 4), RSB, u0.pm, tz); }
            pg8::EpiRelu2 E{HID, LDH, pg8::RowScale{rstd_tab}};
            pg8::gemm_phase<pg8::EpiRelu2, pg8::StaticOrder, GEMM_ALIGN, GEMM_SP2>(lds, g, S, E);
            CVT_SLOT(2, false);
            GRID_BAR();
        }
        if (SITE(8) && IN(p0 + 7)) {
            CVT_SLOT(3, true);
            pg8::Gemm g{HID, WdnT + (size_t)l * DM * LDH, M, DM, DFF, LDH, LDH}; pg8::ORDER4K S; S.init(M, DM, G, bx);
            pg8::EpiResB E{Hb, DM, RSA};
            pg8::gemm_phase<pg8::EpiResB, pg8::ORDER4K, GEMM_ALIGN, GEMM_SP2>(lds, g, S, E);
            CVT_SLOT(3, false);
            GRID_BAR();
        }
        if (SITE(9) && IN(p0 + 8) && l + 1 == DEPTH) {
            FRESH_TID();
            final_norm(Hb, out, final_g, RSA, gwz, ngw, lz);
        }
    }
#undef IN
}

extern "C" void kernel_launch(void* const* d_in, const int* in_sizes, int n_in, void* d_out, int out_size, void* d_ws, size_t ws_size, hipStream_t stream) {
    static int grid = 0;
    if (grid == 0) {
        if (n_in != 14 || in_sizes[0] != M * DM || out_size != M * DM || ws_size < WS_END + ((PROBE_REP_GEMM) ? 256 * MiB : 0)) { fprintf(stderr, "kernel_launch: unexpected shapes (n_in %d, in0 %d, out %d, ws %zu < %zu); nothing launched\n", n_in, n_in > 0 ? in_sizes[0] : -1, out_size, ws_size, (size_t)WS_END); grid = -1; return; }
        int dev = 0, cus = 0, per_cu = 0;
        if (hipGetDevice(&dev) != hipSuccess || hipDeviceGetAttribute(&cus, hipDeviceAttributeMultiprocessorCount, dev) != hipSuccess) { grid = -1; return; }
        if (hipFuncSetAttribute((const void*)hybrid_fwd, hipFuncAttributeMaxDynamicSharedMemorySize, LDS_BYTES) != hipSuccess) { fprintf(stderr, "kernel_launch: hipFuncSetAttribute failed\n"); grid = -1; return; }
        if (hipOccupancyMaxActiveBlocksPerMultiprocessor(&per_cu, (const void*)hybrid_fwd, NWAVES * 64, LDS_BYTES) != hipSuccess || per_cu < 1)
            fprintf(stderr, "kernel_launch: note: occupancy query reports %d workgroups per CU\n", per_cu);
        (void)hipGetLastError();
        if (cus < 256) { fprintf(stderr, "kernel_launch: needs 256 CUs, found %d\n", cus); grid = -1; return; }
        grid = 256;
    }
    if (grid < 0) return;
    if (hipMemsetAsync((char*)d_ws + WS_CTL, 0, CTL_ZERO_BYTES, stream) != hipSuccess) { fprintf(stderr, "kernel_launch: memset failed\n"); return; }
    Args a{};
    for (int i = 0; i < 14; ++i) a.in[i] = (const float*)d_in[i];
    a.out = (float*)d_out; a.ws = (unsigned char*)d_ws;
#if MK_MULTI
    for (int p = 0; p < NPH; ++p) { a.ph_lo = p; a.ph_hi = p + 1; hipLaunchKernelGGL(hybrid_fwd, dim3(grid), dim3(NWAVES * 64), LDS_BYTES, stream, a); }
#else
    a.ph_lo = 0; a.ph_hi = NPH;
    hipLaunchKernelGGL(hybrid_fwd, dim3(grid), dim3(NWAVES * 64), LDS_BYTES, stream, a);
#endif
    const hipError_t le = hipPeekAtLastError();
    if (le != hipSuccess) fprintf(stderr, "kernel_launch: launch failed: %s\n", hipGetErrorName(le));
}
```

Baseline: 10.31 ms.

## Block hidden activations and down weights, compute rope on the fly, restructure SGU

The squared-ReLU hidden activations and the down-projection weights are stored in a 256x64 tiled (blocked) layout, and the down GEMM reads both operands through new blocked addressing. RoPE cos/sin tables are replaced by on-the-fly hardware sin/cos computed from a small inverse-frequency table, which removes table loads and the table-build pass. The SGU queue with register prefetch becomes a simple per-unit function run through the generic queue, and weight-conversion steps are interleaved into the attention and SGU queues. Risks include lower rope precision from the hardware trig approximations and the loss of the SGU prefetch overlap.

```diff
diff --git a/kernel.hip b/kernel.hip
--- a/kernel.hip
+++ b/kernel.hip
@@ -15,6 +15,7 @@
 
 struct Unit { int pm, pn; };
 struct Gemm { const bf16_t* A; const bf16_t* Bt; int M, N, K, lda, ldb; };
+__host__ __device__ __forceinline__ size_t blocked_off(int row, int col, int K) { return (((size_t)(row >> 8) * (K >> 6) + (col >> 6)) * 256 + (row & 255)) * 64 + (col & 63); }
 
 struct StaticOrder {
     int nM, nN, nwg, G, c;
@@ -56,30 +57,29 @@
 };
 struct EpiIn {
     static constexpr bool PERM = true, AFTER_DRAIN = false;
-    bf16_t* O; int ldc; RowScale rs; const float* cosT; const float* sinT; float* sgup; int seq;
+    bf16_t* O; int ldc; RowScale rs; const float* invrev; float* sgup; int seq;
     __device__ __forceinline__ void operator()(const f32x4 (&acc)[2][2][4][2], const Unit& u, int wr, int wc, int fr, int fq) const {
         const int pn = u.pn, row0 = u.pm * BM + wr * 64 + fr;
         const bool rope = (pn >= 8 && pn < 16) || (pn >= 24 && pn < 34);
         if (rope) {
             const float qs = (pn >= 24 && pn < 32) ? 0.08838834764831845f * 1.4426950408889634f : ((pn >= 12 && pn < 16) ? 0.08838834764831845f : 1.0f);
             const int dp = 32 * (wc & 1) + 8 * fq, colr = pn * BM + 128 * (wc >> 1) + dp;
-            f32x4 tc[4];
-            { const float* cp = cosT + (size_t)(row0 & (seq - 1)) * 64 + dp; const float* sp = sinT + (size_t)(row0 & (seq - 1)) * 64 + dp;
-              tc[0] = *(const f32x4*)cp; tc[1] = *(const f32x4*)(cp + 4); tc[2] = *(const f32x4*)sp; tc[3] = *(const f32x4*)(sp + 4); }
+            f32x4 fr0 = *(const f32x4*)(invrev + dp), fr1 = *(const f32x4*)(invrev + dp + 4);
 #pragma unroll
             for (int gi = 0; gi < 8; ++gi) { const int ai = gi >> 2, m = gi & 3;
                 const int row = row0 + ai * HALF + m * 16; bf16_t* rowp = O + (size_t)row * ldc + colr;
-                const f32x4 c0 = tc[0], c1 = tc[1], s0 = tc[2], s1 = tc[3];
-                if (gi < 7) { const int rown = row0 + ((gi + 1) >> 2) * HALF + ((gi + 1) & 3) * 16;
-                    const float* cp = cosT + (size_t)(rown & (seq - 1)) * 64 + dp; const float* sp = sinT + (size_t)(rown & (seq - 1)) * 64 + dp;
-                    tc[0] = *(const f32x4*)cp; tc[1] = *(const f32x4*)(cp + 4); tc[2] = *(const f32x4*)sp; tc[3] = *(const f32x4*)(sp + 4); }
+                const float pos = (float)(row & (seq - 1));
+                f32x4 c0, c1, s0, s1;
+#pragma unroll
+                for (int e = 0; e < 4; ++e) { const float t0 = __builtin_amdgcn_fractf(pos * fr0[e]), t1 = __builtin_amdgcn_fractf(pos * fr1[e]);
+                    c0[e] = __builtin_amdgcn_cosf(t0); s0[e] = __builtin_amdgcn_sinf(t0); c1[e] = __builtin_amdgcn_cosf(t1); s1[e] = __builtin_amdgcn_sinf(t1); }
                 const float rsc = rs.get(u.pm, wr * 64 + fr + ai * HALF + m * 16) * qs;
                 const f32x4 l0 = acc[ai][0][m][0] * rsc, l1 = acc[ai][0][m][1] * rsc, h0 = acc[ai][1][m][0] * rsc, h1 = acc[ai][1][m][1] * rsc;
                 const f32x4 ol0 = l0 * c0 - h0 * s0, ol1 = l1 * c1 - h1 * s1, oh0 = h0 * c0 + l0 * s0, oh1 = h1 * c1 + l1 * s1;
                 u32x4 wl, wh;
                 wl.x = cvt_pk_bf16(ol0[0], ol0[1]); wl.y = cvt_pk_bf16(ol0[2], ol0[3]); wl.z = cvt_pk_bf16(ol1[0], ol1[1]); wl.w = cvt_pk_bf16(ol1[2], ol1[3]);
                 wh.x = cvt_pk_bf16(oh0[0], oh0[1]); wh.y = cvt_pk_bf16(oh0[2], oh0[3]); wh.z = cvt_pk_bf16(oh1[0], oh1[1]); wh.w = cvt_pk_bf16(oh1[2], oh1[3]);
-                *(u32x4*)(rowp) = wl; *(u32x4*)(rowp + 64) = wh; }
+                EPI_STORE16(rowp, wl); EPI_STORE16(rowp + 64, wh); }
         } else {
             const int col0 = pn * BM + wc * 32 + 8 * fq;
             const bool act = pn < 8, stats = pn >= 4 && pn < 8;
@@ -96,7 +96,7 @@
                             s += ((v0[0] + v0[1]) + (v0[2] + v0[3])) + ((v1[0] + v1[1]) + (v1[2] + v1[3]));
                             ss += ((v0[0] * v0[0] + v0[1] * v0[1]) + (v0[2] * v0[2] + v0[3] * v0[3])) + ((v1[0] * v1[0] + v1[1] * v1[1]) + (v1[2] * v1[2] + v1[3] * v1[3])); }
                         u32x4 w; w.x = cvt_pk_bf16(v0[0], v0[1]); w.y = cvt_pk_bf16(v0[2], v0[3]); w.z = cvt_pk_bf16(v1[0], v1[1]); w.w = cvt_pk_bf16(v1[2], v1[3]);
-                        *(u32x4*)(rowp + bj * HALF) = w; }
+                        EPI_STORE16(rowp + bj * HALF, w); }
                     if (stats) { s += __shfl_xor(s, 16); ss += __shfl_xor(ss, 16); s += __shfl_xor(s, 32); ss += __shfl_xor(ss, 32);
                         if (fq == 0) *(f32x2*)(sgup + ((size_t)row * 16 + (pn - 4) * 4 + wc) * 2) = (f32x2){s, ss}; } }
         }
@@ -104,19 +104,20 @@
 };
 struct EpiRelu2 {
     static constexpr bool PERM = true, AFTER_DRAIN = false;
-    bf16_t* O; int ldc; RowScale rs;
+    bf16_t* O; int K2; RowScale rs;
     __device__ __forceinline__ void operator()(const f32x4 (&acc)[2][2][4][2], const Unit& u, int wr, int wc, int fr, int fq) const {
-        const int row0 = u.pm * BM + wr * 64 + fr, col0 = u.pn * BM + wc * 32 + 8 * fq;
+        const int rl0 = wr * 64 + fr;
+        bf16_t* base = O + ((size_t)u.pm * (K2 >> 6) + 4 * u.pn + (wc >> 1)) * 16384 + rl0 * 64 + 32 * (wc & 1) + 8 * fq;
 #pragma unroll
         for (int ai = 0; ai < 2; ++ai)
 #pragma unroll
-            for (int m = 0; m < 4; ++m) { bf16_t* rowp = O + (size_t)(row0 + ai * HALF + m * 16) * ldc + col0;
-                const float rsc = rs.get(u.pm, wr * 64 + fr + ai * HALF + m * 16);
+            for (int m = 0; m < 4; ++m) { const int rl = rl0 + ai * HALF + m * 16;
+                const float rsc = rs.get(u.pm, rl);
 #pragma unroll
                 for (int bj = 0; bj < 2; ++bj) { f32x4 v0 = acc[ai][bj][m][0] * rsc, v1 = acc[ai][bj][m][1] * rsc;
                     v0 = __builtin_elementwise_max(v0, (f32x4){0.f, 0.f, 0.f, 0.f}); v1 = __builtin_elementwise_max(v1, (f32x4){0.f, 0.f, 0.f, 0.f}); v0 = v0 * v0; v1 = v1 * v1;
                     u32x4 w; w.x = cvt_pk_bf16(v0[0], v0[1]); w.y = cvt_pk_bf16(v0[2], v0[3]); w.z = cvt_pk_bf16(v1[0], v1[1]); w.w = cvt_pk_bf16(v1[2], v1[3]);
-                    EPI_STORE16(rowp + bj * HALF, w); } }
+                    EPI_STORE16(base + 64 * (ai * HALF + m * 16) + 32768 * bj, w); } }
     }
 };
 struct EpiResB {
@@ -184,7 +185,7 @@
     __device__ __forceinline__ void a_ready(const Unit&) const {}
     __device__ __forceinline__ void done(const Unit&) const {}
 };
-template <class Epi, class Sched, bool ALIGN_EPI = false, bool SP2 = false>
+template <class Epi, class Sched, bool ALIGN_EPI = false, bool SP2 = false, bool ABLK = false, bool BBLK = false>
 __device__ __forceinline__ void gemm_phase(PG8_LAS unsigned char* lds, const Gemm g, const Sched& S, const Epi& E) {
     int tid = threadIdx.x; asm volatile("" : "+v"(tid));
     const int wid = __builtin_amdgcn_readfirstlane(tid >> 6), lane = tid & 63, wr = wid >> 2, wc = wid & 3, fr = lane & 15, fq = lane >> 4;
@@ -192,10 +193,10 @@
     unsigned voffA[2], voffB[2];
 #pragma unroll
     for (int i = 0; i < 2; ++i) { int R, C; stage_rc(tid * 16 + i * 8192, R, C); const int Rb = Epi::PERM ? ((R & ~31) + perm32(R & 31)) : R;
-        voffA[i] = (unsigned)(R * g.lda + C) * 2u; voffB[i] = (unsigned)(Rb * g.ldb + C) * 2u; }
-    const size_t kstep = (size_t)(BK * 2);
-    const size_t hstepA = (size_t)HALF * g.lda * 2, hstepB = (size_t)HALF * g.ldb * 2;
-    const size_t tstepA = 2 * hstepA, tstepB = 2 * hstepB;
+        voffA[i] = (unsigned)(R * (ABLK ? 64 : g.lda) + C) * 2u; voffB[i] = (unsigned)(Rb * (BBLK ? 64 : g.ldb) + C) * 2u; }
+    const size_t kstepA = ABLK ? 32768 : 128, kstepB = BBLK ? 32768 : 128;
+    const size_t hstepA = (size_t)HALF * (ABLK ? 64 : g.lda) * 2, hstepB = (size_t)HALF * (BBLK ? 64 : g.ldb) * 2;
+    const size_t tstepA = ABLK ? (size_t)(K / 64) * 32768 : (size_t)256 * g.lda * 2, tstepB = BBLK ? (size_t)(K / 64) * 32768 : (size_t)256 * g.ldb * 2;
     const unsigned ldsw = (unsigned)wid * 1024u;
     const int aoff = lds_byte(wr * 64 + fr, fq * 8), boff = lds_byte(wc * 32 + fr, fq * 8);
 #define PG8_SA(b, h) (((b) * 2 + (h)) * HTB)
@@ -228,13 +229,13 @@
         PG8_STAGE(PG8_SB(0, 0), cB, voffB); PG8_STAGE(PG8_SB(0, 1), cB + hstepB, voffB); PG8_STAGE(PG8_SA(0, 0), cA, voffA); PG8_STAGE(PG8_SA(0, 1), cA + hstepA, voffA);
         if (wr == 1) PG8_BAR;
         PG8_WAIT_V(2); PG8_BAR;
-        PG8_STAGE(PG8_SB(1, 0), cB + kstep, voffB); PG8_STAGE(PG8_SA(1, 0), cA + kstep, voffA); PG8_STAGE(PG8_SB(1, 1), cB + hstepB + kstep, voffB);
+        PG8_STAGE(PG8_SB(1, 0), cB + kstepB, voffB); PG8_STAGE(PG8_SA(1, 0), cA + kstepA, voffA); PG8_STAGE(PG8_SB(1, 1), cB + hstepB + kstepB, voffB);
         PG8_WAIT_V(6); PG8_BAR;
     } else {
         PG8_STAGE(PG8_SB(0, 0), cB, voffB); PG8_STAGE(PG8_SA(0, 0), cA, voffA); PG8_STAGE(PG8_SB(0, 1), cB + hstepB, voffB); PG8_STAGE(PG8_SA(0, 1), cA + hstepA, voffA);
         if (wr == 1) PG8_BAR;
         PG8_WAIT_V(4); PG8_BAR;
-        PG8_STAGE(PG8_SB(1, 0), cB + kstep, voffB); PG8_STAGE(PG8_SA(1, 0), cA + kstep, voffA); PG8_STAGE(PG8_SB(1, 1), cB + hstepB + kstep, voffB);
+        PG8_STAGE(PG8_SB(1, 0), cB + kstepB, voffB); PG8_STAGE(PG8_SA(1, 0), cA + kstepA, voffA); PG8_STAGE(PG8_SB(1, 1), cB + hstepB + kstepB, voffB);
         PG8_WAIT_V(6); PG8_BAR;
     }
     for (;;) {
@@ -242,9 +243,9 @@
         const char* nA = has_next ? (const char*)g.A + (size_t)nxt.pm * tstepA : cA; const char* nB = has_next ? (const char*)g.Bt + (size_t)nxt.pn * tstepB : cB;
         for (int t = 0; t < nt; t += 2) {
             const bool last = (t == nt - 2);
-            const char* a1 = cA + (size_t)(t + 1) * kstep;
-            const char* a2 = last ? nA : cA + (size_t)(t + 2) * kstep; const char* b2 = last ? nB : cB + (size_t)(t + 2) * kstep;
-            const char* a3 = a2 + kstep; const char* b3 = b2 + kstep;
+            const char* a1 = cA + (size_t)(t + 1) * kstepA;
+            const char* a2 = last ? nA : cA + (size_t)(t + 2) * kstepA; const char* b2 = last ? nB : cB + (size_t)(t + 2) * kstepB;
+            const char* a3 = a2 + kstepA; const char* b3 = b2 + kstepB;
             if (last && has_next) S.a_ready(nxt);
             if constexpr (SP2) {
             PG8_LDB(B0, 0, 0); PG8_LDB(B1, 0, 1); PG8_SCHED; PG8_LDA(At, 0, 0); PG8_STAGE(PG8_SA(1, 1), a1 + hstepA, voffA);
@@ -492,7 +493,7 @@
 
 __host__ __device__ __forceinline__ bool win_rope_tile(int t) { return (t >= 8 && t < 16) || (t >= 24 && t < 34); }
 __host__ __device__ __forceinline__ int win_phys_col(int n) { if (!win_rope_tile(n >> 8)) return n; const int cl = n & 255; return (n & ~255) | (cl & 63) | ((cl & 64) << 1) | ((cl & 128) >> 1); }
-template <bool PERMUTE>
+template <bool PERMUTE, bool BLOCKED = false>
 __device__ __forceinline__ void cvt_tile64(const float* W, int K, int N, bf16* WT, int ldo, const float* gk, LAS float* scr, int tile, int lane) {
     const int nblk = N >> 6, kb = tile / nblk, nb = tile - kb * nblk, k0 = 64 * kb, n0 = 64 * nb;
     const int lk = lane >> 4, ln = (lane & 15) * 4;
@@ -510,7 +511,7 @@
 #pragma unroll
     for (int j = 0; j < 8; ++j) { const int n = (lane >> 3) + 8 * j; const LAS float* s = scr + (8 * kc) * 65 + n;
         v4u o; o[0] = cvt_pk_bf16(s[0 * 65], s[1 * 65]); o[1] = cvt_pk_bf16(s[2 * 65], s[3 * 65]); o[2] = cvt_pk_bf16(s[4 * 65], s[5 * 65]); o[3] = cvt_pk_bf16(s[6 * 65], s[7 * 65]);
-        *(v4u*)(WT + (size_t)(nrow0 + n) * ldo + k0 + 8 * kc) = o; }
+        *(v4u*)(WT + (BLOCKED ? pg8::blocked_off(nrow0 + n, k0 + 8 * kc, K) : (size_t)(nrow0 + n) * ldo + k0 + 8 * kc)) = o; }
     LDS_WAIT(); asm volatile("" ::: "memory");
 }
 struct CvtCtx { const float* w_in; const float* w_out; const float* w_up; const float* w_down; const float* g_mix; const float* g_mlp; bf16* WinT; bf16* WoutT; bf16* WupT; bf16* WdnT; };
@@ -520,7 +521,7 @@
     const int l = batch;
     if (wi < CVT_OUT) { cvt_tile64<false>(c.w_out + (size_t)l * DM * DM, DM, DM, c.WoutT + (size_t)l * DM * DM, DM, nullptr, scr, 8 * wi + wave, lane); return; } wi -= CVT_OUT;
     if (wi < CVT_UP) { cvt_tile64<false>(c.w_up + (size_t)l * DM * DFF, DM, DFF, c.WupT + (size_t)l * DFF * DM, DM, c.g_mlp + l * DM, scr, 8 * wi + wave, lane); return; } wi -= CVT_UP;
-    if (wi < CVT_DN) { cvt_tile64<false>(c.w_down + (size_t)l * DFF * DM, DFF, DM, c.WdnT + (size_t)l * DM * LDH, LDH, nullptr, scr, 8 * wi + wave, lane); return; } wi -= CVT_DN;
+    if (wi < CVT_DN) { cvt_tile64<false, true>(c.w_down + (size_t)l * DFF * DM, DFF, DM, c.WdnT + (size_t)l * DM * DFF, 0, nullptr, scr, 8 * wi + wave, lane); return; } wi -= CVT_DN;
     cvt_tile64<true>(c.w_in + (size_t)1 * DM * INW, DM, INW, c.WinT + (size_t)1 * INW * DM, DM, c.g_mix + 1 * DM, scr, 8 * wi + wave, lane);
 }
 struct KArgs { const float* in[14]; float* out; unsigned char* ws; int ph_lo, ph_hi; };
@@ -543,7 +544,7 @@
     AttnItem a; a.hq = unit & 15; a.n = (unit >> 4) & 31; a.b = unit >> 9; a.kh = a.hq >> 2;
     a.jb0 = a.n > 0 ? a.n - 1 : 0; a.jb1 = a.n < NCH - 1 ? a.n + 1 : NCH - 1; a.row0 = (size_t)a.b * SEQ + (size_t)a.n * CHUNK; return a;
 }
-__device__ __forceinline__ void attn_queue(ldsp lds, const bf16* proj, bf16* mix, const float* sink, unsigned* qw, volatile LAS int* qslot, int nitems, int tid) {
+__device__ __forceinline__ void attn_queue(ldsp lds, const bf16* proj, bf16* mix, const float* sink, unsigned* qw, volatile LAS int* qslot, int nitems, int tid, int batch, int& ci, int cvt_per_item) {
     const int lane = tid & 63, w = __builtin_amdgcn_readfirstlane(tid >> 6), fr = lane & 15, fq = lane >> 4;
     const ldsp TK = lds, TV = lds + TILE_BYTES, TPp = lds + 2 * TILE_BYTES;
     const int i = 16 * w + fr;
@@ -635,83 +636,62 @@
         for (int k = 0; k < 4; ++k) { const int q = lane + 64 * k, r = q >> 4, ch = q & 15;
             *(v4u*)(obase + (size_t)r * DM + 8 * ch) = *(const LAS v4u*)(TPp + offb(16 * w + r, ch)); }
         item = item_next;
-    }
-}
-
-struct SguRegs { f32x4 ws[8]; TileRegs rv; f32x4 sp[2]; };
-__device__ __forceinline__ void sgu_fetch(SguRegs& R, const bf16* proj, const float* sgup, const float* w_s, int unit, int tid) {
+        cvt_step(batch, ci, cvt_per_item, lds, tid);
+    }
+}
+
+__device__ __forceinline__ void sgu_unit(ldsp lds, const bf16* proj, bf16* mix, const float* sgup, const float* ln_g, const float* ln_b, const float* w_s, const float* b_s, int unit, int tid) {
+    const int lane = tid & 63, w = __builtin_amdgcn_readfirstlane(tid >> 6), fr = lane & 15, fq = lane >> 4;
     const int g = unit & 7, n = (unit >> 3) & 31, b = unit >> 8;
-    const size_t row0 = (size_t)b * SEQ + (size_t)n * CHUNK;
-    const float* ws = w_s + (size_t)g * CHUNK * CHUNK;
-#pragma unroll
-    for (int i = 0; i < 4; ++i) { const int ck = tid + 512 * i, r = ck >> 4, ch = ck & 15; R.ws[2 * i] = *(const f32x4*)(ws + r * 128 + 8 * ch); R.ws[2 * i + 1] = *(const f32x4*)(ws + r * 128 + 8 * ch + 4); }
-    tile_fetch(R.rv, proj + row0 * INW + C_V + g * HDIM, INW, tid);
-    const f32x4* p = (const f32x4*)(sgup + ((row0 + (tid >> 2)) * 16 + 4 * (tid & 3)) * 2); R.sp[0] = p[0]; R.sp[1] = p[1];
-}
-__device__ __forceinline__ void sgu_queue(ldsp lds, const bf16* proj, bf16* mix, const float* sgup, const float* ln_g, const float* ln_b, const float* w_s, const float* b_s,
-                                          unsigned* qw, volatile LAS int* qslot, int nitems, int tid) {
-    const int lane = tid & 63, w = __builtin_amdgcn_readfirstlane(tid >> 6), fr = lane & 15;
     const ldsp TA = lds, TB = lds + TILE_BYTES;
     LAS float* stat = (LAS float*)(lds + 3 * TILE_BYTES);
-    __syncthreads();
-    if (tid == 0) *qslot = (int)__hip_atomic_fetch_add(qw, 1u, __ATOMIC_RELAXED, __HIP_MEMORY_SCOPE_AGENT);
-    __syncthreads();
-    int item = *qslot;
-    SguRegs R;
-    if (item < nitems) sgu_fetch(R, proj, sgup, w_s, item, tid);
-    while (item < nitems) {
-        const int g = item & 7, n = (item >> 3) & 31, b = item >> 8;
-        const size_t row0 = (size_t)b * SEQ + (size_t)n * CHUNK;
-        int nxt = 0; if (tid == 0) nxt = (int)__hip_atomic_fetch_add(qw, 1u, __ATOMIC_RELAXED, __HIP_MEMORY_SCOPE_AGENT);
-        __syncthreads();
-        { const int tok = tid >> 2, q = tid & 3;
-          float s = (R.sp[0][0] + R.sp[0][2]) + (R.sp[1][0] + R.sp[1][2]), ss = (R.sp[0][1] + R.sp[0][3]) + (R.sp[1][1] + R.sp[1][3]);
-          s += __shfl_xor(s, 1); ss += __shfl_xor(ss, 1); s += __shfl_xor(s, 2); ss += __shfl_xor(ss, 2);
-          const float mean = s * (1.f / 1024.f), var = fmaxf(ss * (1.f / 1024.f) - mean * mean, 0.f);
-          if (q == 0) { stat[2 * tok] = mean; stat[2 * tok + 1] = rsqrtf(var + NORM_EPS); } }
-#pragma unroll
-        for (int i = 0; i < 4; ++i) { const int ck = tid + 512 * i, r = ck >> 4, ch = ck & 15;
-            const f32x4 x = R.ws[2 * i], y = R.ws[2 * i + 1];
-            v4u v; v[0] = cvt_pk_bf16(x[0], x[1]); v[1] = cvt_pk_bf16(x[2], x[3]); v[2] = cvt_pk_bf16(y[0], y[1]); v[3] = cvt_pk_bf16(y[2], y[3]);
-            *(LAS v4u*)(TA + offb(r, ch)) = v; }
-        __syncthreads();
-#pragma unroll
-        for (int i = 0; i < 4; ++i) { const int ck = tid + 512 * i, r = ck >> 4, ch = ck & 15;
-            const v4u v = R.rv.v[i];
-            const float mean = stat[2 * r], rstd = stat[2 * r + 1];
-            const f32x4 g0 = *(const f32x4*)(ln_g + g * HDIM + 8 * ch), g1 = *(const f32x4*)(ln_g + g * HDIM + 8 * ch + 4);
-            const f32x4 b0 = *(const f32x4*)(ln_b + g * HDIM + 8 * ch), b1 = *(const f32x4*)(ln_b + g * HDIM + 8 * ch + 4);
-            v4u o;
-            o[0] = cvt_pk_bf16((bf_lo(v[0]) - mean) * rstd * g0[0] + b0[0], (bf_hi(v[0]) - mean) * rstd * g0[1] + b0[1]);
-            o[1] = cvt_pk_bf16((bf_lo(v[1]) - mean) * rstd * g0[2] + b0[2], (bf_hi(v[1]) - mean) * rstd * g0[3] + b0[3]);
-            o[2] = cvt_pk_bf16((bf_lo(v[2]) - mean) * rstd * g1[0] + b1[0], (bf_hi(v[2]) - mean) * rstd * g1[1] + b1[1]);
-            o[3] = cvt_pk_bf16((bf_lo(v[3]) - mean) * rstd * g1[2] + b1[2], (bf_hi(v[3]) - mean) * rstd * g1[3] + b1[3]);
-            *(LAS v4u*)(TB + offb(r, ch)) = o; }
-        if (tid == 0) *qslot = nxt;
-        const bf16* ubase = proj + (row0 + 16 * w) * INW + C_U + g * HDIM;
-        v4u ur[4];
-#pragma unroll
-        for (int k = 0; k < 4; ++k) { const int q = lane + 64 * k; ur[k] = *(const v4u*)(ubase + (size_t)(q >> 4) * INW + 8 * (q & 15)); }
-        const float bs = b_s[g * CHUNK + 16 * w + fr];
-        __syncthreads();
-        const int item_next = *qslot;
-        if (item_next < nitems) sgu_fetch(R, proj, sgup, w_s, item_next, tid);
-        f32x4 acc[8]; zero8(acc);
-        mm128<false, true>(acc, TA, TB, w, lane);
-#pragma unroll
-        for (int c = 0; c < 8; ++c) acc[c] = acc[c] + bs;
-        store_acc_tile(TA, acc, w, lane);
-        LDS_WAIT();
-        bf16* obase = mix + (row0 + 16 * w) * DM + MIX_A + g * HDIM;
-#pragma unroll
-        for (int k = 0; k < 4; ++k) { const int q = lane + 64 * k, r = q >> 4, ch = q & 15;
-            const v4u s = *(const LAS v4u*)(TA + offb(16 * w + r, ch)), u = ur[k];
-            v4u o;
-#pragma unroll
-            for (int e = 0; e < 4; ++e) o[e] = cvt_pk_bf16(bf_lo(u[e]) * bf_lo(s[e]), bf_hi(u[e]) * bf_hi(s[e]));
-            *(v4u*)(obase + (size_t)r * DM + 8 * ch) = o; }
-        item = item_next;
-    }
+    const size_t row0 = (size_t)b * SEQ + (size_t)n * CHUNK;
+    __syncthreads();
+    { const int tok = tid >> 2, q = tid & 3;
+      const f32x4* p = (const f32x4*)(sgup + ((row0 + tok) * 16 + 4 * q) * 2);
+      const f32x4 a = p[0], c = p[1];
+      float s = (a[0] + a[2]) + (c[0] + c[2]), ss = (a[1] + a[3]) + (c[1] + c[3]);
+      s += __shfl_xor(s, 1); ss += __shfl_xor(ss, 1); s += __shfl_xor(s, 2); ss += __shfl_xor(ss, 2);
+      const float mean = s * (1.f / 1024.f), var = fmaxf(ss * (1.f / 1024.f) - mean * mean, 0.f);
+      if (q == 0) { stat[2 * tok] = mean; stat[2 * tok + 1] = rsqrtf(var + NORM_EPS); } }
+    const float* ws = w_s + (size_t)g * CHUNK * CHUNK;
+#pragma unroll
+    for (int i = 0; i < 4; ++i) { const int ck = tid + 512 * i, r = ck >> 4, ch = ck & 15;
+        const f32x4 x = *(const f32x4*)(ws + r * 128 + 8 * ch), y = *(const f32x4*)(ws + r * 128 + 8 * ch + 4);
+        v4u v; v[0] = cvt_pk_bf16(x[0], x[1]); v[1] = cvt_pk_bf16(x[2], x[3]); v[2] = cvt_pk_bf16(y[0], y[1]); v[3] = cvt_pk_bf16(y[2], y[3]);
+        *(LAS v4u*)(TA + offb(r, ch)) = v; }
+    TileRegs rv; tile_fetch(rv, proj + row0 * INW + C_V + g * HDIM, INW, tid);
+    __syncthreads();
+#pragma unroll
+    for (int i = 0; i < 4; ++i) { const int ck = tid + 512 * i, r = ck >> 4, ch = ck & 15;
+        const v4u v = rv.v[i];
+        const float mean = stat[2 * r], rstd = stat[2 * r + 1];
+        const f32x4 g0 = *(const f32x4*)(ln_g + g * HDIM + 8 * ch), g1 = *(const f32x4*)(ln_g + g * HDIM + 8 * ch + 4);
+        const f32x4 b0 = *(const f32x4*)(ln_b + g * HDIM + 8 * ch), b1 = *(const f32x4*)(ln_b + g * HDIM + 8 * ch + 4);
+        v4u o;
+        o[0] = cvt_pk_bf16((bf_lo(v[0]) - mean) * rstd * g0[0] + b0[0], (bf_hi(v[0]) - mean) * rstd * g0[1] + b0[1]);
+        o[1] = cvt_pk_bf16((bf_lo(v[1]) - mean) * rstd * g0[2] + b0[2], (bf_hi(v[1]) - mean) * rstd * g0[3] + b0[3]);
+        o[2] = cvt_pk_bf16((bf_lo(v[2]) - mean) * rstd * g1[0] + b1[0], (bf_hi(v[2]) - mean) * rstd * g1[1] + b1[1]);
+        o[3] = cvt_pk_bf16((bf_lo(v[3]) - mean) * rstd * g1[2] + b1[2], (bf_hi(v[3]) - mean) * rstd * g1[3] + b1[3]);
+        *(LAS v4u*)(TB + offb(r, ch)) = o; }
+    __syncthreads();
+    f32x4 acc[8]; zero8(acc);
+    mm128<false, true>(acc, TA, TB, w, lane);
+    const int i = 16 * w + fr;
+    const float bs = b_s[g * CHUNK + i];
+#pragma unroll
+    for (int c = 0; c < 8; ++c) acc[c] = acc[c] + bs;
+    store_acc_tile(TA, acc, w, lane);
+    LDS_WAIT();
+    const bf16* ubase = proj + (row0 + 16 * w) * INW + C_U + g * HDIM;
+    bf16* obase = mix + (row0 + 16 * w) * DM + MIX_A + g * HDIM;
+#pragma unroll
+    for (int k = 0; k < 4; ++k) { const int q = lane + 64 * k, r = q >> 4, ch = q & 15;
+        const v4u s = *(const LAS v4u*)(TA + offb(16 * w + r, ch)), u = *(const v4u*)(ubase + (size_t)r * INW + 8 * ch);
+        v4u o;
+#pragma unroll
+        for (int e = 0; e < 4; ++e) o[e] = cvt_pk_bf16(bf_lo(u[e]) * bf_lo(s[e]), bf_hi(u[e]) * bf_hi(s[e]));
+        *(v4u*)(obase + (size_t)r * DM + 8 * ch) = o; }
 }
 
 __device__ __forceinline__ void ret_chain(ldsp lds, const bf16* proj, bf16* st, const float* ldr, int item, int tid) {
@@ -934,9 +914,7 @@
 #if CVT_ALL_IN_P0
         { int ci0 = bx, ci1 = bx; cvt_step(0, ci0, 1 << 30, lds, tz); cvt_step(1, ci1, 1 << 30, lds, tz); }
 #endif
-        for (int e = bx * (NWAVES * 64) + tz; e < SEQ * 64; e += G * NWAVES * 64) { const int pos = e >> 6, i2 = e & 63;
-            const float inv = powf(10000.0f, -(float)(2 * i2) / 128.0f), ang = (float)pos * inv;
-            cosT[e] = cosf(ang); sinT[e] = sinf(ang); }
+        if (bx == 0 && tz < 64) cosT[tz] = powf(10000.0f, -(float)(2 * tz) / 128.0f) * 0.15915494309189535f;
         cvt_rows_bf16(x_in, Hb, RSA, gwz, ngw, lz);
         GRID_BAR();
     }
@@ -956,7 +934,7 @@
         pg8::EpiNone E{(float*)HID};
         pg8::gemm_phase<pg8::EpiNone, decltype(S), GEMM_ALIGN, GEMM_SP2>(lds, g, S, E);
 #else
-        pg8::EpiRelu2 E{HID, LDH, pg8::RowScale{rstd_tab}};
+        pg8::EpiRelu2 E{HID, DFF, pg8::RowScale{rstd_tab}};
         pg8::gemm_phase<pg8::EpiRelu2, decltype(S), GEMM_ALIGN, GEMM_SP2>(lds, g, S, E);
 #endif
         GRID_BAR();
@@ -969,7 +947,7 @@
             CVT_SLOT(0, true);
             pg8::Gemm g{Hb, WinT + (size_t)l * INW * DM, M, INW, DM, DM, DM}; pg8::StaticOrder S; S.init(M, INW, G, bx);
             { pg8::Unit u0; S.next(0, u0); FRESH_TID(); build_rstd(rstd_tab + 256 * (u0.pm >> 4), RSA, u0.pm, tz); }
-            pg8::EpiIn E{PROJ, INW, pg8::RowScale{rstd_tab}, cosT, sinT, SGUP, SEQ};
+            pg8::EpiIn E{PROJ, INW, pg8::RowScale{rstd_tab}, cosT, SGUP, SEQ};
             pg8::gemm_phase<pg8::EpiIn, pg8::StaticOrder, GEMM_ALIGN, GEMM_SP2>(lds, g, S, E);
             CVT_SLOT(0, false);
             GRID_BAR();
@@ -986,17 +964,19 @@
 #if PROBE_MIXPART == 1
             RUN_QUEUE((20 - 2 * l), 64, ret_chain(lds, PROJ, ST, ret_ld + l * 2 * NRH, item, tz));
 #elif PROBE_MIXPART == 2
-            attn_queue(lds, PROJ, MIX, attn_sink + l * NQH, ctl + CW_Q + 64 * (20 - 2 * l), qslot, 2048, tz);
+            { int cix = 1 << 30; attn_queue(lds, PROJ, MIX, attn_sink + l * NQH, ctl + CW_Q + 64 * (20 - 2 * l), qslot, 2048, tz, l, cix, 0); }
 #elif PROBE_MIXPART == 3
-            sgu_queue(lds, PROJ, MIX, SGUP, sgu_ln_g + l * 1024, sgu_ln_b + l * 1024, sgu_w + (size_t)l * NSG * CHUNK * CHUNK, sgu_b + l * NSG * CHUNK, ctl + CW_Q + 64 * (20 - 2 * l), qslot, 1024, tz);
+            RUN_QUEUE((20 - 2 * l), 1024, sgu_unit(lds, PROJ, MIX, SGUP, sgu_ln_g + l * 1024, sgu_ln_b + l * 1024, sgu_w + (size_t)l * NSG * CHUNK * CHUNK, sgu_b + l * NSG * CHUNK, item, tz));
 #endif
             __syncthreads(); GRID_BAR();
 #endif
             RUN_QUEUE(0, 64, ret_chain(lds, PROJ, ST, ret_ld + l * 2 * NRH, item, tz));
 
 
-            attn_queue(lds, PROJ, MIX, attn_sink + l * NQH, ctl + CW_Q + 64 * (3 * l + 1) + 64 * 6 * rep, qslot, 2048, tz);
-            sgu_queue(lds, PROJ, MIX, SGUP, sgu_ln_g + l * 1024, sgu_ln_b + l * 1024, sgu_w + (size_t)l * NSG * CHUNK * CHUNK, sgu_b + l * NSG * CHUNK, ctl + CW_Q + 64 * (3 * l + 2) + 64 * 6 * rep, qslot, 1024, tz);
+            int ci = (CVT_ALL_IN_P0 || CVT_STAGGER) ? (1 << 30) : bx;
+            attn_queue(lds, PROJ, MIX, attn_sink + l * NQH, ctl + CW_Q + 64 * (3 * l + 1) + 64 * 6 * rep, qslot, 2048, tz, l, ci, CVT_PER_ITEM);
+            RUN_QUEUE(2, 1024, { sgu_unit(lds, PROJ, MIX, SGUP, sgu_ln_g + l * 1024, sgu_ln_b + l * 1024, sgu_w + (size_t)l * NSG * CHUNK * CHUNK, sgu_b + l * NSG * CHUNK, item, tz); cvt_step(l, ci, CVT_PER_ITEM, lds, tz); });
+            if (!CVT_STAGGER) cvt_step(l, ci, 1 << 30, lds, tz);
 #undef RUN_QUEUE
             GRID_BAR();
         }
@@ -1024,16 +1004,16 @@
             CVT_SLOT(2, true);
             pg8::Gemm g{Hb, WupT + (size_t)l * DFF * DM, M, DFF, DM, DM, DM}; pg8::StaticOrder S; S.init(M, DFF, G, bx);
             { pg8::Unit u0; S.next(0, u0); FRESH_TID(); build_rstd(rstd_tab + 256 * (u0.pm >> 4), RSB, u0.pm, tz); }
-            pg8::EpiRelu2 E{HID, LDH, pg8::RowScale{rstd_tab}};
+            pg8::EpiRelu2 E{HID, DFF, pg8::RowScale{rstd_tab}};
             pg8::gemm_phase<pg8::EpiRelu2, pg8::StaticOrder, GEMM_ALIGN, GEMM_SP2>(lds, g, S, E);
             CVT_SLOT(2, false);
             GRID_BAR();
         }
         if (SITE(8) && IN(p0 + 7)) {
             CVT_SLOT(3, true);
-            pg8::Gemm g{HID, WdnT + (size_t)l * DM * LDH, M, DM, DFF, LDH, LDH}; pg8::ORDER4K S; S.init(M, DM, G, bx);
+            pg8::Gemm g{HID, WdnT + (size_t)l * DM * DFF, M, DM, DFF, 64, 64}; pg8::ORDER4K S; S.init(M, DM, G, bx);
             pg8::EpiResB E{Hb, DM, RSA};
-            pg8::gemm_phase<pg8::EpiResB, pg8::ORDER4K, GEMM_ALIGN, GEMM_SP2>(lds, g, S, E);
+            pg8::gemm_phase<pg8::EpiResB, pg8::ORDER4K, GEMM_ALIGN, GEMM_SP2, true, true>(lds, g, S, E);
             CVT_SLOT(3, false);
             GRID_BAR();
         }
```

Result: no change. 10.28 ms (-0.3%).
